# Optimization experiments

Measured on AMD Instinct MI355X. Metric: run time of the kernel, lower is better.

The kernel has to match this reference:

```python
"""One inference step (1 layer) of a hybrid decoder: parallel head groups of an HGRN2 gated linear recurrence and a chunked gMLP-style spatial-gating mixer, followed by a SwiGLU FFN. Sandwich RMSNorm and adaLN shift/scale/gate from a per-sequence conditioning vector wrap both sub-layers.

Inputs:
  x_prompt (BATCH, SEQ, D_MODEL), x_sample (DEC_BATCH, DEC_SEQ, D_MODEL)
  state_hgrn (DEPTH, DEC_BATCH, H_A, DK_A, DV_A): HGRN2 recurrent state after PAST_LEN tokens
  c_prompt (BATCH, D_MODEL), c_sample (DEC_BATCH, D_MODEL): conditioning vectors
  then the weights (leading DEPTH axis; lb_logits has DEPTH+1 rows).
Returns the tuple:
  y_prompt (BATCH, SEQ, D_MODEL)
  y_sample (DEC_BATCH, DEC_SEQ, D_MODEL)
  state_hgrn_prompt (DEPTH, BATCH, H_A, DK_A, DV_A)      final recurrent state of prompts
  state_hgrn_sample (DEPTH, DEC_BATCH, H_A, DK_A, DV_A)  updated recurrent state of samples
  state_cmlp_v_prompt (DEPTH, BATCH, R_p, H_B, DH_B)    normalised v rows of the chunk holding the last prompt token (R_p = 128 here)
  state_cmlp_v_sample (DEPTH, DEC_BATCH, DEC_SEQ, H_B, DH_B) normalised v rows of the new chunk started at PAST_LEN
"""
import jax, jax.numpy as jnp
from jax import lax

D_MODEL = 1024
BATCH = 8
SEQ = 2048
DEPTH = 1
DEC_BATCH = 128
DEC_SEQ = 8

D_MIX = D_MODEL
D_A = D_MIX // 2
D_B = D_MIX - D_A
H_A = 4
DK_A = D_A // H_A
DV_A = D_A // H_A
H_B = 4
DH_B = D_B // H_B
CMLP_CHUNK = 128
GLA_CHUNK = 64
D_FF = -(-8 * D_MODEL // (3 * 256)) * 256
N_IN = 4 * D_A + 2 * D_B
EPS = 1e-6


def rmsnorm(x, g):
    xf = x.astype(jnp.float32)
    y = xf * lax.rsqrt(jnp.mean(xf * xf, axis=-1, keepdims=True) + EPS)
    return (y * g.astype(jnp.float32)).astype(x.dtype)


def layernorm(x, g, b):
    xf = x.astype(jnp.float32)
    mu = jnp.mean(xf, axis=-1, keepdims=True)
    xc = xf - mu
    y = xc * lax.rsqrt(jnp.mean(xc * xc, axis=-1, keepdims=True) + EPS)
    return (y * g.astype(jnp.float32) + b.astype(jnp.float32)).astype(x.dtype)


def hgrn2_recurrence(q, logf, k, v, s0):
    """Per-token causal S_t = diag(f_t) S_{t-1} + k_t v_t^T, o_t = S_t^T q_t, evaluated blockwise.
    q, logf, k: (B, L, H, K); v: (B, L, H, V); s0: (B, H, K, V) float32."""
    B, L = q.shape[0], q.shape[1]
    C = GLA_CHUNK
    N = -(-L // C)
    pad = N * C - L
    padw = ((0, 0), (0, pad), (0, 0), (0, 0))
    q, logf, k, v = [jnp.pad(a.astype(jnp.float32), padw).reshape((B, N, C) + a.shape[2:])
                     for a in (q, logf, k, v)]
    b = jnp.cumsum(logf, axis=2)
    b_last = b[:, :, -1:]
    qd = q * jnp.exp(b)
    kd = k * jnp.exp(-b)
    causal = jnp.tril(jnp.ones((C, C), dtype=bool))
    scores = jnp.einsum('bnthk,bnshk->bnhts', qd, kd)
    scores = jnp.where(causal, scores, 0.0)
    o_intra = jnp.einsum('bnhts,bnshv->bnthv', scores, v)
    k_end = k * jnp.exp(b_last - b)
    ds = jnp.einsum('bnshk,bnshv->bnhkv', k_end, v)
    decay = jnp.exp(b_last[:, :, 0])

    def step(s, inp):
        d, dsn = inp
        return d[..., None] * s + dsn, s

    s_final, s_start = lax.scan(step, s0, (jnp.moveaxis(decay, 1, 0), jnp.moveaxis(ds, 1, 0)))
    s_start = jnp.moveaxis(s_start, 0, 1)
    o_inter = jnp.einsum('bnthk,bnhkv->bnthv', qd, s_start)
    o = (o_intra + o_inter).reshape(B, N * C, q.shape[3], v.shape[4])[:, :L]
    return o, s_final


def hgrn2_mixer(zq, zf, zi, zg, lb, gnorm_w, s0):
    B, L, _ = zq.shape
    q = zq.reshape(B, L, H_A, DK_A)
    lbh = lb.reshape(H_A, DK_A)
    f = lbh + (1.0 - lbh) * jax.nn.sigmoid(zf.reshape(B, L, H_A, DK_A).astype(jnp.float32))
    logf = jnp.log(f)
    k = 1.0 - f
    v = zi.reshape(B, L, H_A, DV_A)
    o, s_new = hgrn2_recurrence(q, logf, k, v, s0.astype(jnp.float32))
    o = rmsnorm(o, gnorm_w) * jax.nn.silu(zg.reshape(B, L, H_A, DV_A).astype(jnp.float32))
    return o.reshape(B, L, D_A).astype(zq.dtype), s_new


def chunk_mlp_mixer(zu, zv, ln_g, ln_b, w_s, b_s):
    """gMLP spatial gating within 128-position chunks, causal (lower-triangular W_s per group)."""
    B, L, _ = zu.shape
    C = CMLP_CHUNK
    u = jax.nn.gelu(zu).reshape(B, L, H_B, DH_B)
    v = layernorm(jax.nn.gelu(zv), ln_g, ln_b).reshape(B, L, H_B, DH_B)
    N = -(-L // C)
    pad = N * C - L
    vp = jnp.pad(v, ((0, 0), (0, pad), (0, 0), (0, 0))).reshape(B, N, C, H_B, DH_B)
    ws = jnp.where(jnp.tril(jnp.ones((C, C), dtype=bool)), w_s, 0.0)
    mixed = jnp.einsum('hts,bnshd->bnthd', ws, vp) + jnp.transpose(b_s)[None, None, :, :, None]
    mixed = mixed.reshape(B, N * C, H_B, DH_B)[:, :L]
    out = (u * mixed).reshape(B, L, D_B)
    v_rows = v[:, ((L - 1) // C) * C:]
    return out, v_rows


def decoder_layer(x, c, s0, lb, w_ada, b_ada, norm_pre_mix, norm_post_mix, w_in, gnorm_w,
                  ln_v_g, ln_v_b, w_spatial, b_spatial, w_out, norm_pre_ffn, norm_post_ffn,
                  w_gate, w_up, w_down):
    mod = (jax.nn.silu(c) @ w_ada + b_ada)[:, None, :]
    sh1, sc1, g1, sh2, sc2, g2 = jnp.split(mod, 6, axis=-1)
    h = rmsnorm(x, norm_pre_mix) * (1.0 + sc1) + sh1
    z = h @ w_in
    zq, zf, zi, zg, zu, zv = jnp.split(
        z, [D_A, 2 * D_A, 3 * D_A, 4 * D_A, 4 * D_A + D_B], axis=-1)
    oa, s_new = hgrn2_mixer(zq, zf, zi, zg, lb, gnorm_w, s0)
    ob, v_rows = chunk_mlp_mixer(zu, zv, ln_v_g, ln_v_b, w_spatial, b_spatial)
    m = jnp.concatenate([oa, ob], axis=-1) @ w_out
    x = x + g1 * rmsnorm(m, norm_post_mix)
    h2 = rmsnorm(x, norm_pre_ffn) * (1.0 + sc2) + sh2
    f = (jax.nn.silu(h2 @ w_gate) * (h2 @ w_up)) @ w_down
    x = x + g2 * rmsnorm(f, norm_post_ffn)
    return x, s_new, v_rows


def setup_inputs(seed: int = 0) -> dict:
    key = jax.random.key(seed)
    ks = jax.random.split(key, 24)

    def nrm(k, shape, s):
        return s * jax.random.normal(k, shape, jnp.float32)

    return {
        "x_prompt": nrm(ks[0], (BATCH, SEQ, D_MODEL), 1.0),
        "x_sample": nrm(ks[1], (DEC_BATCH, DEC_SEQ, D_MODEL), 1.0),
        "state_hgrn": nrm(ks[2], (DEPTH, DEC_BATCH, H_A, DK_A, DV_A), 0.5),
        "c_prompt": nrm(ks[3], (BATCH, D_MODEL), 1.0),
        "c_sample": nrm(ks[4], (DEC_BATCH, D_MODEL), 1.0),
        "lb_logits": nrm(ks[5], (DEPTH + 1, D_A), 0.1),
        "w_ada": nrm(ks[6], (DEPTH, D_MODEL, 6 * D_MODEL), 0.3 * D_MODEL ** -0.5),
        "b_ada": nrm(ks[7], (DEPTH, 6 * D_MODEL), 0.1),
        "norm_pre_mix": 1.0 + nrm(ks[8], (DEPTH, D_MODEL), 0.1),
        "norm_post_mix": 1.0 + nrm(ks[9], (DEPTH, D_MODEL), 0.1),
        "w_in": nrm(ks[10], (DEPTH, D_MODEL, N_IN), D_MODEL ** -0.5),
        "gnorm_w": 1.0 + nrm(ks[11], (DEPTH, DV_A), 0.1),
        "ln_v_g": 1.0 + nrm(ks[12], (DEPTH, D_B), 0.1),
        "ln_v_b": nrm(ks[13], (DEPTH, D_B), 0.1),
        "w_spatial": nrm(ks[14], (DEPTH, H_B, CMLP_CHUNK, CMLP_CHUNK), CMLP_CHUNK ** -0.5),
        "b_spatial": 1.0 + nrm(ks[15], (DEPTH, H_B, CMLP_CHUNK), 0.1),
        "w_out": nrm(ks[16], (DEPTH, D_MIX, D_MODEL), D_MIX ** -0.5),
        "norm_pre_ffn": 1.0 + nrm(ks[17], (DEPTH, D_MODEL), 0.1),
        "norm_post_ffn": 1.0 + nrm(ks[18], (DEPTH, D_MODEL), 0.1),
        "w_gate": nrm(ks[19], (DEPTH, D_MODEL, D_FF), D_MODEL ** -0.5),
        "w_up": nrm(ks[20], (DEPTH, D_MODEL, D_FF), D_MODEL ** -0.5),
        "w_down": nrm(ks[21], (DEPTH, D_FF, D_MODEL), D_FF ** -0.5),
    }


def reference(x_prompt, x_sample, state_hgrn, c_prompt, c_sample, lb_logits, w_ada, b_ada,
              norm_pre_mix, norm_post_mix, w_in, gnorm_w, ln_v_g, ln_v_b, w_spatial, b_spatial,
              w_out, norm_pre_ffn, norm_post_ffn, w_gate, w_up, w_down):
    lb_all = jnp.cumsum(jax.nn.softmax(lb_logits.astype(jnp.float32), axis=0), axis=0)
    xp, xs = x_prompt, x_sample
    s_p_list, s_s_list, v_p_list, v_s_list = [], [], [], []
    for l in range(DEPTH):
        params = (w_ada[l], b_ada[l], norm_pre_mix[l], norm_post_mix[l], w_in[l], gnorm_w[l],
                  ln_v_g[l], ln_v_b[l], w_spatial[l], b_spatial[l], w_out[l], norm_pre_ffn[l],
                  norm_post_ffn[l], w_gate[l], w_up[l], w_down[l])
        s0_prompt = jnp.zeros((xp.shape[0], H_A, DK_A, DV_A), jnp.float32)
        xp, sp, vp = decoder_layer(xp, c_prompt, s0_prompt, lb_all[l], *params)
        xs, ss, vs = decoder_layer(xs, c_sample, state_hgrn[l], lb_all[l], *params)
        s_p_list.append(sp.astype(x_prompt.dtype))
        s_s_list.append(ss.astype(state_hgrn.dtype))
        v_p_list.append(vp)
        v_s_list.append(vs)
    state_hgrn_prompt = jnp.stack(s_p_list)
    state_hgrn_sample = jnp.stack(s_s_list)
    state_cmlp_v_prompt = jnp.stack(v_p_list)
    state_cmlp_v_sample = jnp.stack(v_s_list)
    return (xp, xs, state_hgrn_prompt, state_hgrn_sample, state_cmlp_v_prompt, state_cmlp_v_sample)
```

## Files before the change

### kernel.hip

```cpp
#define MK_N_LAUNCHES 1
#include <hip/hip_runtime.h>
#include <hip/hip_cooperative_groups.h>
#include <cstdio>
#include <cstdint>
namespace pg8 {
#define PG8_LAS __attribute__((address_space(3)))
typedef unsigned short bf16_t;
typedef short bf16x8 __attribute__((ext_vector_type(8)));
typedef float f32x4 __attribute__((ext_vector_type(4)));
typedef unsigned u32x4 __attribute__((ext_vector_type(4)));
constexpr int BM = 256, BK = 64, HALF = 128, HTB = HALF * BK * 2  , STAGE_BYTES = 8 * HTB, NXCD = 8, WGM = 8;

__host__ __device__ __forceinline__ int lds_byte(int r, int c) { const int st = (r >> 4) * 2 + (c >> 5), rr = r & 15, cc = c & 31, ob = rr * 64 + cc * 2; return st * 1024 + (ob ^ (((ob >> 9) & 1) << 5)); }
__host__ __device__ __forceinline__ void stage_rc(int b, int& R, int& C) { const int st = b / 1024, sb = b % 1024, swz = sb ^ (((sb >> 9) & 1) << 5); R = (st >> 1) * 16 + swz / 64; C = (st & 1) * 32 + (swz % 64) / 2; }
__host__ __device__ __forceinline__ int perm32(int rho) { const int n = rho >> 4, i = rho & 15; return 8 * (i >> 2) + 4 * n + (i & 3); }

struct Unit { int pm, pn; };
struct Gemm { const bf16_t* A; const bf16_t* Bt; int M, N, K; };

struct StaticOrder {
    int nM, nN, nwg, G, c;
    __host__ __device__ void init(int M, int N, int G_, int c_) { nM = M / BM; nN = N / BM; nwg = nM * nN; G = G_; c = c_; }
    __host__ __device__ bool next(int i, Unit& u) const {
        const long L = (long)i * G + c; if (L >= nwg) return false;
        int wgid = (int)L; { const int q = nwg / NXCD, r = nwg % NXCD, xcd = wgid % NXCD, off = wgid / NXCD; wgid = (xcd < r ? xcd * (q + 1) : r * (q + 1) + (xcd - r) * q) + off; }
        const int nig = WGM * nN, gid = wgid / nig, fm = gid * WGM, gsz = (nM - fm) < WGM ? (nM - fm) : WGM;
        u.pm = fm + ((wgid % nig) % gsz); u.pn = (wgid % nig) / gsz; return true;
    }
    __device__ __forceinline__ void a_ready(const Unit&) const {}
    __device__ __forceinline__ void done(const Unit&) const {}
};
__device__ __forceinline__ unsigned cvt_pk_bf16(float lo, float hi) { unsigned r; asm volatile("v_cvt_pk_bf16_f32 %0, %1, %2" : "=v"(r) : "v"(lo), "v"(hi)); return r; }
struct EpiStore {
    static constexpr bool PERM = true, AFTER_DRAIN = false;
    bf16_t* O; int ldc;
    __device__ __forceinline__ void operator()(const f32x4 (&acc)[2][2][4][2], const Unit& u, int wr, int wc, int fr, int fq) const {
        const int row0 = u.pm * BM + wr * 64 + fr, col0 = u.pn * BM + wc * 32 + 8 * fq;
#pragma unroll
        for (int ai = 0; ai < 2; ++ai)
#pragma unroll
            for (int m = 0; m < 4; ++m) { bf16_t* rowp = O + (size_t)(row0 + ai * HALF + m * 16) * ldc + col0;
#pragma unroll
                for (int bj = 0; bj < 2; ++bj) { const f32x4 v0 = acc[ai][bj][m][0], v1 = acc[ai][bj][m][1];
                    u32x4 w; w.x = cvt_pk_bf16(v0[0], v0[1]); w.y = cvt_pk_bf16(v0[2], v0[3]); w.z = cvt_pk_bf16(v1[0], v1[1]); w.w = cvt_pk_bf16(v1[2], v1[3]);
                    *(u32x4*)(rowp + bj * HALF) = w; } }
    }
};
__device__ __forceinline__ float silu_f(float x) { return x * __builtin_amdgcn_rcpf(1.f + __expf(-x)); }
struct EpiSwiGLU {
    static constexpr bool PERM = true, AFTER_DRAIN = false;
    bf16_t* O; int ldc;
    __device__ __forceinline__ void operator()(const f32x4 (&acc)[2][2][4][2], const Unit& u, int wr, int wc, int fr, int fq) const {
        const int row0 = u.pm * BM + wr * 64 + fr, col0 = u.pn * HALF + wc * 32 + 8 * fq;
#pragma unroll
        for (int ai = 0; ai < 2; ++ai)
#pragma unroll
            for (int m = 0; m < 4; ++m) { bf16_t* rowp = O + (size_t)(row0 + ai * HALF + m * 16) * ldc + col0;
                const f32x4 g0 = acc[ai][0][m][0], g1 = acc[ai][0][m][1], u0 = acc[ai][1][m][0], u1 = acc[ai][1][m][1];
                u32x4 w;
                w.x = cvt_pk_bf16(silu_f(g0[0]) * u0[0], silu_f(g0[1]) * u0[1]); w.y = cvt_pk_bf16(silu_f(g0[2]) * u0[2], silu_f(g0[3]) * u0[3]);
                w.z = cvt_pk_bf16(silu_f(g1[0]) * u1[0], silu_f(g1[1]) * u1[1]); w.w = cvt_pk_bf16(silu_f(g1[2]) * u1[2], silu_f(g1[3]) * u1[3]);
                *(u32x4*)rowp = w; }
    }
};
template <class Epi, class Sched, bool ALIGN_EPI = false, bool SP2 = false>
__device__ __forceinline__ void gemm_phase(PG8_LAS unsigned char* lds, const Gemm g, const Sched& S, const Epi& E) {
    const int tid = threadIdx.x, wid = __builtin_amdgcn_readfirstlane(tid >> 6), lane = tid & 63, wr = wid >> 2, wc = wid & 3, fr = lane & 15, fq = lane >> 4;
    const int K = g.K, nt = K / BK;
    unsigned voffA[2], voffB[2];
#pragma unroll
    for (int i = 0; i < 2; ++i) { int R, C; stage_rc(tid * 16 + i * 8192, R, C); const int Rb = Epi::PERM ? ((R & ~31) + perm32(R & 31)) : R;
        voffA[i] = (unsigned)(R * K + C) * 2u; voffB[i] = (unsigned)(Rb * K + C) * 2u; }
    const size_t kstep = (size_t)(BK * 2);
    const size_t hstep = (size_t)HALF * K * 2;
    const size_t tstep = 2 * hstep;
    const unsigned ldsw = (unsigned)wid * 1024u;
    const int aoff = lds_byte(wr * 64 + fr, fq * 8), boff = lds_byte(wc * 32 + fr, fq * 8);
#define PG8_SA(b, h) (((b) * 2 + (h)) * HTB)
#define PG8_SB(b, h) ((4 + (b) * 2 + (h)) * HTB)
#define PG8_STAGE(bufoff, gbase, voff) do { _Pragma("unroll") for (int _i = 0; _i < 2; ++_i) \
        __builtin_amdgcn_global_load_lds((const unsigned*)((const char*)(gbase) + (voff)[_i]), (PG8_LAS unsigned*)(lds + (bufoff) + ldsw + _i * 8192), 16, 0, 0); } while (0)
#define PG8_LDA(dst, b, h) do { _Pragma("unroll") for (int m = 0; m < 4; ++m) _Pragma("unroll") for (int k = 0; k < 2; ++k) dst[m][k] = *(const PG8_LAS bf16x8*)(lds + PG8_SA(b, h) + aoff + m * 2048 + k * 1024); } while (0)
#define PG8_LDB(dst, b, h) do { _Pragma("unroll") for (int n = 0; n < 2; ++n) _Pragma("unroll") for (int k = 0; k < 2; ++k) dst[n][k] = *(const PG8_LAS bf16x8*)(lds + PG8_SB(b, h) + boff + n * 2048 + k * 1024); } while (0)
#define PG8_MMA(ai, bj, At, Bt) do { __builtin_amdgcn_s_setprio(1); _Pragma("unroll") for (int m = 0; m < 4; ++m) _Pragma("unroll") for (int n = 0; n < 2; ++n) _Pragma("unroll") for (int k = 0; k < 2; ++k) \
        acc[ai][bj][m][n] = __builtin_amdgcn_mfma_f32_16x16x32_bf16(Bt[n][k], At[m][k], acc[ai][bj][m][n], 0, 0, 0); __builtin_amdgcn_s_setprio(0); } while (0)
#define PG8_WAIT_V(n) asm volatile("s_waitcnt vmcnt(" #n ")" ::: "memory")
#define PG8_WAIT_L(n) asm volatile("s_waitcnt lgkmcnt(" #n ")" ::: "memory")
#define PG8_BAR __builtin_amdgcn_s_barrier()
#define PG8_SCHED __builtin_amdgcn_sched_barrier(0)
    Unit cur, nxt; int ui = 0;
    if (!S.next(0, cur)) return;
    f32x4 acc[2][2][4][2];
#pragma unroll
    for (int a = 0; a < 2; ++a)
#pragma unroll
        for (int b = 0; b < 2; ++b)
#pragma unroll
            for (int m = 0; m < 4; ++m)
#pragma unroll
                for (int n = 0; n < 2; ++n) acc[a][b][m][n] = (f32x4){0.f, 0.f, 0.f, 0.f};
    bf16x8 At[4][2], B0[2][2], B1[2][2];
    const char* cA = (const char*)g.A + (size_t)cur.pm * tstep; const char* cB = (const char*)g.Bt + (size_t)cur.pn * tstep;
    S.a_ready(cur);
    if constexpr (SP2) {
        PG8_STAGE(PG8_SB(0, 0), cB, voffB); PG8_STAGE(PG8_SB(0, 1), cB + hstep, voffB); PG8_STAGE(PG8_SA(0, 0), cA, voffA); PG8_STAGE(PG8_SA(0, 1), cA + hstep, voffA);
        if (wr == 1) PG8_BAR;
        PG8_WAIT_V(2); PG8_BAR;
        PG8_STAGE(PG8_SB(1, 0), cB + kstep, voffB); PG8_STAGE(PG8_SA(1, 0), cA + kstep, voffA); PG8_STAGE(PG8_SB(1, 1), cB + hstep + kstep, voffB);
        PG8_WAIT_V(6); PG8_BAR;
    } else {
        PG8_STAGE(PG8_SB(0, 0), cB, voffB); PG8_STAGE(PG8_SA(0, 0), cA, voffA); PG8_STAGE(PG8_SB(0, 1), cB + hstep, voffB); PG8_STAGE(PG8_SA(0, 1), cA + hstep, voffA);
        if (wr == 1) PG8_BAR;
        PG8_WAIT_V(4); PG8_BAR;
        PG8_STAGE(PG8_SB(1, 0), cB + kstep, voffB); PG8_STAGE(PG8_SA(1, 0), cA + kstep, voffA); PG8_STAGE(PG8_SB(1, 1), cB + hstep + kstep, voffB);
        PG8_WAIT_V(6); PG8_BAR;
    }
    for (;;) {
        const bool has_next = S.next(ui + 1, nxt);
        const char* nA = has_next ? (const char*)g.A + (size_t)nxt.pm * tstep : cA; const char* nB = has_next ? (const char*)g.Bt + (size_t)nxt.pn * tstep : cB;
        for (int t = 0; t < nt; t += 2) {
            const bool last = (t == nt - 2);
            const char* a1 = cA + (size_t)(t + 1) * kstep;
            const char* a2 = last ? nA : cA + (size_t)(t + 2) * kstep; const char* b2 = last ? nB : cB + (size_t)(t + 2) * kstep;
            const char* a3 = a2 + kstep; const char* b3 = b2 + kstep;
            if (last && has_next) S.a_ready(nxt);
            if constexpr (SP2) {
            PG8_LDB(B0, 0, 0); PG8_LDB(B1, 0, 1); PG8_SCHED; PG8_LDA(At, 0, 0); PG8_STAGE(PG8_SA(1, 1), a1 + hstep, voffA);
            PG8_WAIT_V(8); PG8_WAIT_L(0); PG8_BAR; PG8_MMA(0, 0, At, B0); PG8_MMA(0, 1, At, B1); PG8_BAR; PG8_SCHED;
            PG8_LDA(At, 0, 1); PG8_STAGE(PG8_SB(0, 0), b2, voffB); PG8_STAGE(PG8_SB(0, 1), b2 + hstep, voffB); PG8_STAGE(PG8_SA(0, 0), a2, voffA);
            PG8_WAIT_V(8); PG8_WAIT_L(0); PG8_BAR; PG8_MMA(1, 0, At, B0); PG8_MMA(1, 1, At, B1); PG8_BAR; PG8_SCHED;
            PG8_LDB(B0, 1, 0); PG8_LDB(B1, 1, 1); PG8_SCHED; PG8_LDA(At, 1, 0); PG8_STAGE(PG8_SA(0, 1), a2 + hstep, voffA);
            PG8_WAIT_V(8); PG8_WAIT_L(0); PG8_BAR; PG8_MMA(0, 0, At, B0); PG8_MMA(0, 1, At, B1); PG8_BAR; PG8_SCHED;
            PG8_LDA(At, 1, 1); PG8_STAGE(PG8_SB(1, 0), b3, voffB); PG8_STAGE(PG8_SB(1, 1), b3 + hstep, voffB); PG8_STAGE(PG8_SA(1, 0), a3, voffA);
            PG8_WAIT_V(8); PG8_WAIT_L(0); PG8_BAR; PG8_MMA(1, 0, At, B0); PG8_MMA(1, 1, At, B1); PG8_BAR; PG8_SCHED;
            } else {
            PG8_LDB(B0, 0, 0); PG8_SCHED; PG8_LDA(At, 0, 0); PG8_STAGE(PG8_SA(1, 1), a1 + hstep, voffA);
            PG8_WAIT_L(8); PG8_BAR; PG8_WAIT_L(0); PG8_MMA(0, 0, At, B0); PG8_BAR; PG8_SCHED;
            PG8_LDB(B1, 0, 1); PG8_STAGE(PG8_SB(0, 0), b2, voffB);
            PG8_BAR; PG8_WAIT_L(0); PG8_MMA(0, 1, At, B1); PG8_BAR;
            PG8_LDA(At, 0, 1); PG8_STAGE(PG8_SA(0, 0), a2, voffA);
            PG8_BAR; PG8_WAIT_L(0); PG8_MMA(1, 0, At, B0); PG8_BAR; PG8_SCHED;
            PG8_STAGE(PG8_SB(0, 1), b2 + hstep, voffB);
            PG8_WAIT_V(6); PG8_BAR; PG8_MMA(1, 1, At, B1); PG8_BAR;
            PG8_LDB(B0, 1, 0); PG8_SCHED; PG8_LDA(At, 1, 0); PG8_STAGE(PG8_SA(0, 1), a2 + hstep, voffA);
            PG8_WAIT_L(8); PG8_BAR; PG8_WAIT_L(0); PG8_MMA(0, 0, At, B0); PG8_BAR; PG8_SCHED;
            PG8_LDB(B1, 1, 1); PG8_STAGE(PG8_SB(1, 0), b3, voffB);
            PG8_BAR; PG8_WAIT_L(0); PG8_MMA(0, 1, At, B1); PG8_BAR;
            PG8_LDA(At, 1, 1); PG8_STAGE(PG8_SA(1, 0), a3, voffA);
            PG8_BAR; PG8_WAIT_L(0); PG8_MMA(1, 0, At, B0); PG8_BAR; PG8_SCHED;
            PG8_STAGE(PG8_SB(1, 1), b3 + hstep, voffB);
            PG8_WAIT_V(6); PG8_BAR; PG8_MMA(1, 1, At, B1); PG8_BAR;
            }
        }
        if constexpr (ALIGN_EPI) { if (wr == 0) PG8_BAR; }
        if constexpr (!Epi::AFTER_DRAIN) { E(acc, cur, wr, wc, fr, fq); S.done(cur); }
        if (!has_next) break;
#pragma unroll
        for (int a = 0; a < 2; ++a)
#pragma unroll
            for (int b = 0; b < 2; ++b)
#pragma unroll
                for (int m = 0; m < 4; ++m)
#pragma unroll
                    for (int n = 0; n < 2; ++n) acc[a][b][m][n] = (f32x4){0.f, 0.f, 0.f, 0.f};
        cur = nxt; cA = nA; cB = nB; ++ui;
        if constexpr (ALIGN_EPI) { if (wr == 1) PG8_BAR; }
    }
    PG8_WAIT_V(0);
    if constexpr (!ALIGN_EPI) { if (wr == 0) PG8_BAR; }
    PG8_BAR;
    if constexpr (Epi::AFTER_DRAIN) { E.fused(acc, cur, wr, wc, fr, fq, lds, wid, lane); S.done(cur); }
#undef PG8_SA
#undef PG8_SB
#undef PG8_STAGE
#undef PG8_LDA
#undef PG8_LDB
#undef PG8_MMA
#undef PG8_WAIT_V
#undef PG8_WAIT_L
#undef PG8_BAR
#undef PG8_SCHED
}
}

#define GAS __attribute__((address_space(1)))
#define LAS __attribute__((address_space(3)))
typedef unsigned short bf16;
typedef unsigned v4u __attribute__((ext_vector_type(4)));
typedef unsigned v2u __attribute__((ext_vector_type(2)));
typedef float f32x4 __attribute__((ext_vector_type(4)));
typedef short bf16x8 __attribute__((ext_vector_type(8)));
typedef GAS unsigned gu32;
#define RLX_AGENT __ATOMIC_RELAXED, __HIP_MEMORY_SCOPE_AGENT
#define LDS_WAIT() asm volatile("s_waitcnt lgkmcnt(0)" ::: "memory")
#define VM_WAIT() asm volatile("s_waitcnt vmcnt(0)" ::: "memory")
__device__ __forceinline__ unsigned f2bf(float f) { unsigned u = __builtin_bit_cast(unsigned, f); return (u + 0x7fffu + ((u >> 16) & 1u)) >> 16; }
__device__ __forceinline__ unsigned pk2(float lo, float hi) { return f2bf(lo) | (f2bf(hi) << 16); }
#define XB_TMO      128
#define XB_XCNT(j)  (256  + 64 * (j))
#define XB_XSUB(j)  (1280 + 64 * (j))
#define XB_XGEN(j)  (2304 + 64 * (j))
#define XB_TOP      3328
#define XB_TOPGEN   3392
#define XCD_BAR_WORDS 3456
#define XB_SPIN_CAP (1u << 18)

__device__ __forceinline__ unsigned xb_ld(unsigned* p)              { return __hip_atomic_load(p, __ATOMIC_RELAXED, __HIP_MEMORY_SCOPE_AGENT); }
__device__ __forceinline__ unsigned xb_add(unsigned* p, unsigned v) { return __hip_atomic_fetch_add(p, v, __ATOMIC_RELAXED, __HIP_MEMORY_SCOPE_AGENT); }
__device__ __forceinline__ unsigned xb_xcc_id() { return (unsigned)__builtin_amdgcn_s_getreg((3 << 11) | 20) & 0xFu; }
#define XB_SPIN(cond, bar) do { unsigned _sp = 0; while (cond) { __builtin_amdgcn_s_sleep(1); \
    if ((++_sp & 255u) == 0u) { if (xb_ld(&(bar)[XB_TMO])) break; if (_sp > XB_SPIN_CAP) { atomicAdd(&(bar)[XB_TMO], 1u); break; } } } } while (0)

struct XcdBarrier {
    unsigned* bar; unsigned x;
    volatile LAS unsigned* st;
};

__device__ __forceinline__ XcdBarrier xcd_barrier_post(unsigned* bar, volatile LAS unsigned* st) {
    XcdBarrier b; b.bar = bar; b.x = xb_xcc_id(); b.st = st;
    if (threadIdx.x == 0) (void)xb_add(&bar[XB_XCNT(b.x)], 1u);
    return b;
}
__device__ __forceinline__ void xcd_barrier_complete(unsigned* bar, unsigned x, unsigned& nloc, unsigned& nx) {
    const unsigned G = gridDim.x * gridDim.y * gridDim.z;
    unsigned sum, cnt, mine, sp = 0u;
    for (;;) {
        sum = 0u; cnt = 0u; mine = 0u;
#pragma unroll
        for (unsigned j = 0; j < 16; ++j) { const unsigned c = xb_ld(&bar[XB_XCNT(j)]); sum += c; cnt += (c > 0u) ? 1u : 0u; mine = (j == x) ? c : mine; }
        if (sum == G) break;
        __builtin_amdgcn_s_sleep(1);
        if ((++sp & 255u) == 0u) { if (xb_ld(&bar[XB_TMO])) break; if (sp > XB_SPIN_CAP) { atomicAdd(&bar[XB_TMO], 1u); break; } }
    }
    nloc = mine > 0u ? mine : 1u; nx = cnt > 0u ? cnt : 1u;
}

__device__ __forceinline__ void xcd_barrier(const XcdBarrier& b) {
    asm volatile("s_waitcnt vmcnt(0)" ::: "memory");
    __syncthreads();
    if (threadIdx.x == 0) {
        unsigned* bar = b.bar;
        __builtin_amdgcn_s_waitcnt(0);
        unsigned nloc = b.st[0], nx = b.st[1];
        if (nloc == 0u) { xcd_barrier_complete(bar, b.x, nloc, nx); b.st[0] = nloc; b.st[1] = nx; }
        const unsigned old = xb_add(&bar[XB_XSUB(b.x)], 1u);
        const unsigned gen = old / nloc;
        if (old + 1u == (gen + 1u) * nloc) {
            __builtin_amdgcn_fence(__ATOMIC_RELEASE, "agent");
            asm volatile("s_waitcnt vmcnt(0)" ::: "memory");
            const unsigned og = xb_add(&bar[XB_TOP], 1u);
            const unsigned tg = og / nx;
            if (og + 1u == (tg + 1u) * nx) xb_add(&bar[XB_TOPGEN], 1u);
            else XB_SPIN(xb_ld(&bar[XB_TOPGEN]) == tg, bar);
            __builtin_amdgcn_fence(__ATOMIC_ACQUIRE, "agent");
            xb_add(&bar[XB_XGEN(b.x)], 1u);
            asm volatile("s_waitcnt vmcnt(0)" ::: "memory");
        } else {
            XB_SPIN(xb_ld(&bar[XB_XGEN(b.x)]) == gen, bar);
            __builtin_amdgcn_fence(__ATOMIC_ACQUIRE, "agent");
            asm volatile("s_waitcnt vmcnt(0)" ::: "memory");
        }
    }
    __syncthreads();
}

namespace cg = cooperative_groups;
constexpr int NWAVES = 8, NTHR = 512;
constexpr int DM = 1024, NBP = 8, SEQ = 2048, NBS = 128, DSEQ = 8, MP = NBP * SEQ, MS = NBS * DSEQ, MT = MP + MS, NSEQ = NBP + NBS;
constexpr int NIN = 3072, DFF = 2816, NGU = 2 * DFF, NMOD = 6 * DM;
constexpr int ZQ = 0, ZF = 512, ZI = 1024, ZG = 1536, ZU = 2048, ZV = 2560;
constexpr float EPS = 1e-6f;
constexpr size_t O_Y = 0, O_SP = (size_t)MT * DM, O_SS = O_SP + (size_t)NBP * 4 * 16384, O_VP = O_SS + (size_t)NBS * 4 * 16384, O_VS = O_VP + (size_t)NBP * 128 * 512;
constexpr size_t MiB = 1u << 20;
constexpr size_t OUT_QD = 0, OUT_OI = 16 * MiB;
constexpr size_t WS_CTL = 0, CTL_ZERO_BYTES = 64 * 1024;
constexpr size_t WS_WIN = 1 * MiB, WS_WOUT = 7 * MiB, WS_WGU = 9 * MiB, WS_WDN = 20 * MiB, WS_MOD = 26 * MiB, WS_SC = 30 * MiB, WS_DEC = 31 * MiB;
constexpr size_t WS_H = 32 * MiB, WS_Z = 66 * MiB, WS_DS = 168 * MiB, WS_END = 232 * MiB;
constexpr size_t WS_ACT = WS_Z, WS_MB = WS_DS, WS_FB = WS_DS;
static_assert(WS_WDN + (size_t)DM * DFF * 2 <= WS_MOD && WS_MOD + (size_t)NSEQ * NMOD * 4 <= WS_SC && WS_H + (size_t)MT * DM * 2 <= WS_Z && WS_Z + (size_t)MT * NIN * 2 <= WS_DS, "ws map");
static_assert(WS_ACT + (size_t)MT * DFF * 2 <= WS_DS && WS_DS + (size_t)1024 * 16384 * 4 <= WS_END, "ws map 2");
constexpr int CW_BAR = 4096;
constexpr int RING_BYTES = 131072, LDSCTL_OFF = RING_BYTES, MISC_OFF = LDSCTL_OFF + 320, LDS_BYTES = 147456;
constexpr int NPH = 12;
#ifndef MK_N_LAUNCHES
#define MK_N_LAUNCHES 1
#endif

__device__ __forceinline__ float wave_sum(float v) {
#pragma unroll
    for (int o = 1; o < 64; o <<= 1) v += __shfl_xor(v, o);
    return v;
}
__device__ __forceinline__ float bflo(unsigned u) { return __uint_as_float(u << 16); }
__device__ __forceinline__ float bfhi(unsigned u) { return __uint_as_float(u & 0xffff0000u); }
__device__ __forceinline__ float rcp_f(float x) { return __builtin_amdgcn_rcpf(x); }
__device__ __forceinline__ float sigm_f(float x) { return rcp_f(1.f + __expf(-x)); }
__device__ __forceinline__ float silu2_f(float x) { return x * sigm_f(x); }
__device__ __forceinline__ float gelu_f(float x) { return x * sigm_f(1.5957691216057308f * (x + 0.044715f * x * x * x)); }
__device__ __forceinline__ bf16x8 pack8(f32x4 a, f32x4 b) { v4u t; t.x = pg8::cvt_pk_bf16(a[0], a[1]); t.y = pg8::cvt_pk_bf16(a[2], a[3]); t.z = pg8::cvt_pk_bf16(b[0], b[1]); t.w = pg8::cvt_pk_bf16(b[2], b[3]); return __builtin_bit_cast(bf16x8, t); }
#define MFMA16(a, b, c) __builtin_amdgcn_mfma_f32_16x16x32_bf16((a), (b), (c), 0, 0, 0)

struct Args { const float* in[22]; float* out; unsigned char* ws; int ph_lo, ph_hi, use_cg, pad; };
struct Ctx { LAS unsigned char* lds; int tid, lane, wave, vcu, G; };

__device__ __forceinline__ void transpose_item(const float* W, int K, int N, bf16* WT, int kb, int n0, int drow0, LAS float* scr, int lane) {
    const int k0 = 64 * kb;
#pragma unroll 8
    for (int i = 0; i < 32; ++i) { const int kk = 2 * i + (lane >> 5); scr[kk * 33 + (lane & 31)] = W[(size_t)(k0 + kk) * N + n0 + (lane & 31)]; }
    LDS_WAIT(); asm volatile("" ::: "memory");
    const int c = lane & 7;
#pragma unroll
    for (int j = 0; j < 4; ++j) { const int n = (lane >> 3) + 8 * j; const LAS float* s = scr + (8 * c) * 33 + n;
        v4u o; o.x = pk2(s[0 * 33], s[1 * 33]); o.y = pk2(s[2 * 33], s[3 * 33]); o.z = pk2(s[4 * 33], s[5 * 33]); o.w = pk2(s[6 * 33], s[7 * 33]);
        *(v4u*)(WT + (size_t)(drow0 + n) * K + k0 + 8 * c) = o; }
    LDS_WAIT(); asm volatile("" ::: "memory");
}
__device__ __forceinline__ void phase_p0(const Args& a, const Ctx& C) {
    unsigned char* ws = a.ws;
    { bf16* SC = (bf16*)(ws + WS_SC); const float* cp = a.in[3]; const float* cs = a.in[4];
      for (int e = C.vcu * NTHR + C.tid; e < 144 * DM; e += C.G * NTHR) { const int r = e >> 10; float v = 0.f;
          if (r < NBP) v = silu2_f(cp[e]); else if (r < NSEQ) v = silu2_f(cs[e - NBP * DM]);
          SC[e] = (bf16)f2bf(v); } }
    LAS float* scr = (LAS float*)(C.lds + C.wave * 16384);
    const int gw = C.vcu * NWAVES + C.wave, NGW = C.G * NWAVES;
    constexpr int I_IN = 16 * 96, I_OUT = 16 * 32, I_G = 16 * 88, I_D = 44 * 32, NITEMS = I_IN + I_OUT + 2 * I_G + I_D;
    for (int it = gw; it < NITEMS; it += NGW) {
        int r = it;
        if (r < I_IN) { const int kb = r / 96, n0 = 32 * (r % 96); transpose_item(a.in[10], DM, NIN, (bf16*)(ws + WS_WIN), kb, n0, n0, scr, C.lane); continue; } r -= I_IN;
        if (r < I_OUT) { const int kb = r / 32, n0 = 32 * (r % 32); transpose_item(a.in[16], DM, DM, (bf16*)(ws + WS_WOUT), kb, n0, n0, scr, C.lane); continue; } r -= I_OUT;
        if (r < I_G) { const int kb = r / 88, n0 = 32 * (r % 88); transpose_item(a.in[19], DM, DFF, (bf16*)(ws + WS_WGU), kb, n0, 256 * (n0 >> 7) + (n0 & 127), scr, C.lane); continue; } r -= I_G;
        if (r < I_G) { const int kb = r / 88, n0 = 32 * (r % 88); transpose_item(a.in[20], DM, DFF, (bf16*)(ws + WS_WGU), kb, n0, 256 * (n0 >> 7) + 128 + (n0 & 127), scr, C.lane); continue; } r -= I_G;
        { const int kb = r / 32, n0 = 32 * (r % 32); transpose_item(a.in[21], DFF, DM, (bf16*)(ws + WS_WDN), kb, n0, n0, scr, C.lane); }
    }
}
__device__ __forceinline__ void phase_mod(const Args& a, const Ctx& C) {
    const bf16* SC = (const bf16*)(a.ws + WS_SC); const float* wada = a.in[6]; const float* bada = a.in[7]; float* MOD = (float*)(a.ws + WS_MOD);
    const int i = C.lane & 15, kq = C.lane >> 4;
    LAS f32x4* RED = (LAS f32x4*)C.lds;
    for (int strip = C.vcu; strip < NMOD / 16; strip += C.G) {
        const int n0 = strip * 16;
        f32x4 acc[9];
#pragma unroll
        for (int rb = 0; rb < 9; ++rb) acc[rb] = (f32x4){0.f, 0.f, 0.f, 0.f};
#pragma unroll 2
        for (int kk = 0; kk < 4; ++kk) {
            const int k0 = (C.wave * 4 + kk) * 32 + kq * 8;
            const float* wp = wada + (size_t)k0 * NMOD + n0 + i;
            f32x4 w0, w1;
            w0[0] = wp[0]; w0[1] = wp[(size_t)NMOD]; w0[2] = wp[(size_t)2 * NMOD]; w0[3] = wp[(size_t)3 * NMOD];
            w1[0] = wp[(size_t)4 * NMOD]; w1[1] = wp[(size_t)5 * NMOD]; w1[2] = wp[(size_t)6 * NMOD]; w1[3] = wp[(size_t)7 * NMOD];
            const bf16x8 af = pack8(w0, w1);
#pragma unroll
            for (int rb = 0; rb < 9; ++rb) { const bf16x8 bfr = *(const bf16x8*)(SC + (size_t)(rb * 16 + i) * DM + k0); acc[rb] = MFMA16(af, bfr, acc[rb]); }
        }
#pragma unroll
        for (int rb = 0; rb < 9; ++rb) RED[(C.wave * 9 + rb) * 64 + C.lane] = acc[rb];
        __syncthreads();
        for (int slot = C.tid; slot < 9 * 64; slot += NTHR) { const int rb = slot >> 6, ln = slot & 63, r = rb * 16 + (ln & 15), n = n0 + (ln >> 4) * 4;
            f32x4 sum = *(const f32x4*)(bada + n);
#pragma unroll
            for (int ww = 0; ww < 8; ++ww) sum += RED[(ww * 9 + rb) * 64 + ln];
            if (r < NSEQ) *(f32x4*)(MOD + (size_t)r * NMOD + n) = sum; }
        __syncthreads();
    }
}
__device__ __forceinline__ const float* xrow_ptr(const Args& a, int m) { return m < MP ? a.in[0] + (size_t)m * DM : a.in[1] + (size_t)(m - MP) * DM; }
__device__ __forceinline__ int seq_of(int m) { return m < MP ? (m >> 11) : NBP + ((m - MP) >> 3); }
__device__ __forceinline__ void store4bf(bf16* p, f32x4 v) { v2u o; o.x = pg8::cvt_pk_bf16(v[0], v[1]); o.y = pg8::cvt_pk_bf16(v[2], v[3]); *(v2u*)p = o; }
__device__ __forceinline__ f32x4 load4bf(const bf16* p) { const v2u w = *(const v2u*)p; return (f32x4){bflo(w.x), bfhi(w.x), bflo(w.y), bfhi(w.y)}; }
__device__ __forceinline__ void phase_p1(const Args& a, const Ctx& C) {
    const float* MOD = (const float*)(a.ws + WS_MOD); bf16* H = (bf16*)(a.ws + WS_H); const float* npm = a.in[8];
    for (int m = C.vcu * NWAVES + C.wave; m < MT; m += C.G * NWAVES) {
        const float* xr = xrow_ptr(a, m); const float* md = MOD + (size_t)seq_of(m) * NMOD;
        f32x4 v[4]; float ss = 0.f;
#pragma unroll
        for (int j = 0; j < 4; ++j) { v[j] = *(const f32x4*)(xr + 4 * C.lane + 256 * j); ss += (v[j][0] * v[j][0] + v[j][1] * v[j][1]) + (v[j][2] * v[j][2] + v[j][3] * v[j][3]); }
        const float rs = rsqrtf(wave_sum(ss) * (1.f / DM) + EPS);
#pragma unroll
        for (int j = 0; j < 4; ++j) { const int c = 4 * C.lane + 256 * j;
            const f32x4 g = *(const f32x4*)(npm + c), sh = *(const f32x4*)(md + c), sc = *(const f32x4*)(md + DM + c);
            store4bf(H + (size_t)m * DM + c, v[j] * rs * g * (sc + 1.f) + sh); }
    }
}
__device__ __forceinline__ void phase_p5(const Args& a, const Ctx& C) {
    const float* MOD = (const float*)(a.ws + WS_MOD); bf16* H = (bf16*)(a.ws + WS_H); const bf16* MB = (const bf16*)(a.ws + WS_MB);
    const float* npost = a.in[9]; const float* npre = a.in[17];
    for (int m = C.vcu * NWAVES + C.wave; m < MT; m += C.G * NWAVES) {
        const float* xr = xrow_ptr(a, m); const float* md = MOD + (size_t)seq_of(m) * NMOD;
        f32x4 mv[4]; float ss = 0.f;
#pragma unroll
        for (int j = 0; j < 4; ++j) { mv[j] = load4bf(MB + (size_t)m * DM + 4 * C.lane + 256 * j); ss += (mv[j][0] * mv[j][0] + mv[j][1] * mv[j][1]) + (mv[j][2] * mv[j][2] + mv[j][3] * mv[j][3]); }
        const float rs = rsqrtf(wave_sum(ss) * (1.f / DM) + EPS);
        f32x4 x1[4]; float ss2 = 0.f;
#pragma unroll
        for (int j = 0; j < 4; ++j) { const int c = 4 * C.lane + 256 * j;
            const f32x4 xv = *(const f32x4*)(xr + c), g = *(const f32x4*)(npost + c), g1 = *(const f32x4*)(md + 2 * DM + c);
            x1[j] = xv + g1 * (mv[j] * rs * g);
            *(f32x4*)(a.out + O_Y + (size_t)m * DM + c) = x1[j];
            ss2 += (x1[j][0] * x1[j][0] + x1[j][1] * x1[j][1]) + (x1[j][2] * x1[j][2] + x1[j][3] * x1[j][3]); }
        const float rs2 = rsqrtf(wave_sum(ss2) * (1.f / DM) + EPS);
#pragma unroll
        for (int j = 0; j < 4; ++j) { const int c = 4 * C.lane + 256 * j;
            const f32x4 g = *(const f32x4*)(npre + c), sh = *(const f32x4*)(md + 3 * DM + c), sc = *(const f32x4*)(md + 4 * DM + c);
            store4bf(H + (size_t)m * DM + c, x1[j] * rs2 * g * (sc + 1.f) + sh); }
    }
}
__device__ __forceinline__ void phase_p8(const Args& a, const Ctx& C) {
    const float* MOD = (const float*)(a.ws + WS_MOD); const bf16* FB = (const bf16*)(a.ws + WS_FB); const float* npf = a.in[18];
    for (int m = C.vcu * NWAVES + C.wave; m < MT; m += C.G * NWAVES) {
        const float* md = MOD + (size_t)seq_of(m) * NMOD;
        f32x4 fv[4]; float ss = 0.f;
#pragma unroll
        for (int j = 0; j < 4; ++j) { fv[j] = load4bf(FB + (size_t)m * DM + 4 * C.lane + 256 * j); ss += (fv[j][0] * fv[j][0] + fv[j][1] * fv[j][1]) + (fv[j][2] * fv[j][2] + fv[j][3] * fv[j][3]); }
        const float rs = rsqrtf(wave_sum(ss) * (1.f / DM) + EPS);
#pragma unroll
        for (int j = 0; j < 4; ++j) { const int c = 4 * C.lane + 256 * j; float* op = a.out + O_Y + (size_t)m * DM + c;
            const f32x4 x1 = *(const f32x4*)op, g = *(const f32x4*)(npf + c), g2 = *(const f32x4*)(md + 5 * DM + c);
            *(f32x4*)op = x1 + g2 * (fv[j] * rs * g); }
    }
}
constexpr int A_LF = 0, A_LFS = 132, A_PT = 33792, A_QD = 35840, A_KD = 53248, A_KET = 70656, A_VT = 89088, A_PP = 107520, A_LB = 116736;
__device__ __forceinline__ void unpack16(const v4u a, const v4u b, float (&z)[16]) {
    z[0] = bflo(a.x); z[1] = bfhi(a.x); z[2] = bflo(a.y); z[3] = bfhi(a.y); z[4] = bflo(a.z); z[5] = bfhi(a.z); z[6] = bflo(a.w); z[7] = bfhi(a.w);
    z[8] = bflo(b.x); z[9] = bfhi(b.x); z[10] = bflo(b.y); z[11] = bfhi(b.y); z[12] = bflo(b.z); z[13] = bfhi(b.z); z[14] = bflo(b.w); z[15] = bfhi(b.w);
}
__device__ __forceinline__ void hgrn_pass_a(const Args& a, const Ctx& C, int item) {
    const bf16* Z = (const bf16*)(a.ws + WS_Z); float* DS = (float*)(a.ws + WS_DS); float* DEC = (float*)(a.ws + WS_DEC);
    bf16* QDG = (bf16*)((unsigned char*)a.out + OUT_QD); float* OI = (float*)((unsigned char*)a.out + OUT_OI);
    const float* lbl = a.in[5];
    const int bh = item >> 5, n = item & 31, b = bh >> 2, h = bh & 3, tok0 = b * SEQ + n * 64;
    LAS unsigned char* lds = C.lds; LAS float* LF = (LAS float*)(lds + A_LF); LAS float* PT = (LAS float*)(lds + A_PT); LAS float* LB = (LAS float*)(lds + A_LB);
    const int tid = C.tid, w = C.wave, i = C.lane & 15, kq = C.lane >> 4;
    if (tid < 128) { const float l0 = lbl[h * 128 + tid], l1 = lbl[512 + h * 128 + tid]; LB[tid] = rcp_f(1.f + __expf(l1 - l0)); }
    __syncthreads();
    const int t = tid >> 3, c0 = (tid & 7) * 16;
    const bf16* zrow = Z + (size_t)(tok0 + t) * NIN + h * 128 + c0;
    float kk[16];
    const v4u f0 = *(const v4u*)(zrow + ZF), f1 = *(const v4u*)(zrow + ZF + 8);
    const v4u q0 = *(const v4u*)(zrow + ZQ), q1 = *(const v4u*)(zrow + ZQ + 8), i0 = *(const v4u*)(zrow + ZI), i1 = *(const v4u*)(zrow + ZI + 8);
    { float z[16]; unpack16(f0, f1, z);
#pragma unroll
      for (int j = 0; j < 16; ++j) { const float lb = LB[c0 + j], sg = sigm_f(z[j]); const float f = lb + (1.f - lb) * sg; kk[j] = (1.f - lb) * (1.f - sg); LF[t * A_LFS + c0 + j] = __logf(f); } }
    __syncthreads();
    { const int k = tid & 127, part = tid >> 7; float run = 0.f;
#pragma unroll
      for (int r = 0; r < 16; ++r) { LAS float* p = LF + (part * 16 + r) * A_LFS + k; run += *p; *p = run; }
      PT[part * 128 + k] = run; }
    __syncthreads();
    { const int k = tid & 127, part = tid >> 7;
      const float off = (part > 0 ? PT[k] : 0.f) + (part > 1 ? PT[128 + k] : 0.f) + (part > 2 ? PT[256 + k] : 0.f);
      if (part > 0) {
#pragma unroll
          for (int r = 0; r < 16; ++r) LF[(part * 16 + r) * A_LFS + k] += off; } }
    __syncthreads();
    { float q[16]; unpack16(q0, q1, q);
      float qd[16], kd[16], ke[16];
#pragma unroll
      for (int j = 0; j < 16; ++j) { const float bb = LF[t * A_LFS + c0 + j], bl = LF[63 * A_LFS + c0 + j];
          qd[j] = q[j] * __expf(bb); kd[j] = kk[j] * __expf(-bb); ke[j] = kk[j] * __expf(bl - bb);
          if (t == 63) DEC[(size_t)item * 128 + c0 + j] = __expf(bl); }
      v4u o0, o1;
      o0.x = pg8::cvt_pk_bf16(qd[0], qd[1]); o0.y = pg8::cvt_pk_bf16(qd[2], qd[3]); o0.z = pg8::cvt_pk_bf16(qd[4], qd[5]); o0.w = pg8::cvt_pk_bf16(qd[6], qd[7]);
      o1.x = pg8::cvt_pk_bf16(qd[8], qd[9]); o1.y = pg8::cvt_pk_bf16(qd[10], qd[11]); o1.z = pg8::cvt_pk_bf16(qd[12], qd[13]); o1.w = pg8::cvt_pk_bf16(qd[14], qd[15]);
      *(LAS v4u*)(lds + A_QD + t * 272 + c0 * 2) = o0; *(LAS v4u*)(lds + A_QD + t * 272 + c0 * 2 + 16) = o1;
      bf16* qg = QDG + (size_t)(tok0 + t) * 512 + h * 128 + c0; *(v4u*)qg = o0; *(v4u*)(qg + 8) = o1;
      o0.x = pg8::cvt_pk_bf16(kd[0], kd[1]); o0.y = pg8::cvt_pk_bf16(kd[2], kd[3]); o0.z = pg8::cvt_pk_bf16(kd[4], kd[5]); o0.w = pg8::cvt_pk_bf16(kd[6], kd[7]);
      o1.x = pg8::cvt_pk_bf16(kd[8], kd[9]); o1.y = pg8::cvt_pk_bf16(kd[10], kd[11]); o1.z = pg8::cvt_pk_bf16(kd[12], kd[13]); o1.w = pg8::cvt_pk_bf16(kd[14], kd[15]);
      *(LAS v4u*)(lds + A_KD + t * 272 + c0 * 2) = o0; *(LAS v4u*)(lds + A_KD + t * 272 + c0 * 2 + 16) = o1;
      const unsigned vi[8] = {i0.x, i0.y, i0.z, i0.w, i1.x, i1.y, i1.z, i1.w};
#pragma unroll
      for (int j = 0; j < 16; ++j) {
          *(LAS unsigned short*)(lds + A_KET + (c0 + j) * 144 + t * 2) = (unsigned short)f2bf(ke[j]);
          *(LAS unsigned short*)(lds + A_VT + (c0 + j) * 144 + t * 2) = (unsigned short)((j & 1) ? (vi[j >> 1] >> 16) : (vi[j >> 1] & 0xffffu)); } }
    __syncthreads();
    { const int tb = w >> 1;
#pragma unroll
      for (int e = 0; e < 2; ++e) { const int sb = 2 * (w & 1) + e; f32x4 acc = (f32x4){0.f, 0.f, 0.f, 0.f};
#pragma unroll
          for (int ks = 0; ks < 4; ++ks) { const bf16x8 A = *(const LAS bf16x8*)(lds + A_KD + (16 * sb + i) * 272 + (ks * 32 + kq * 8) * 2), B = *(const LAS bf16x8*)(lds + A_QD + (16 * tb + i) * 272 + (ks * 32 + kq * 8) * 2);
              acc = MFMA16(A, B, acc); }
          const int tt = 16 * tb + i, s0 = 16 * sb + kq * 4;
          v2u o; o.x = pg8::cvt_pk_bf16(s0 <= tt ? acc[0] : 0.f, s0 + 1 <= tt ? acc[1] : 0.f); o.y = pg8::cvt_pk_bf16(s0 + 2 <= tt ? acc[2] : 0.f, s0 + 3 <= tt ? acc[3] : 0.f);
          *(LAS v2u*)(lds + A_PP + tt * 144 + s0 * 2) = o; } }
    { bf16x8 A2[2];
#pragma unroll
      for (int sc = 0; sc < 2; ++sc) A2[sc] = *(const LAS bf16x8*)(lds + A_KET + (16 * w + i) * 144 + (sc * 32 + kq * 8) * 2);
#pragma unroll
      for (int vb = 0; vb < 8; ++vb) { f32x4 acc = (f32x4){0.f, 0.f, 0.f, 0.f};
#pragma unroll
          for (int sc = 0; sc < 2; ++sc) { const bf16x8 B = *(const LAS bf16x8*)(lds + A_VT + (16 * vb + i) * 144 + (sc * 32 + kq * 8) * 2); acc = MFMA16(A2[sc], B, acc); }
          *(f32x4*)(DS + (size_t)item * 16384 + (16 * vb + i) * 128 + 16 * w + kq * 4) = acc; } }
    __syncthreads();
    { bf16x8 A3[2];
#pragma unroll
      for (int sc = 0; sc < 2; ++sc) A3[sc] = *(const LAS bf16x8*)(lds + A_VT + (16 * w + i) * 144 + (sc * 32 + kq * 8) * 2);
#pragma unroll
      for (int tb = 0; tb < 4; ++tb) { f32x4 acc = (f32x4){0.f, 0.f, 0.f, 0.f};
#pragma unroll
          for (int sc = 0; sc < 2; ++sc) { const bf16x8 B = *(const LAS bf16x8*)(lds + A_PP + (16 * tb + i) * 144 + (sc * 32 + kq * 8) * 2); acc = MFMA16(A3[sc], B, acc); }
          *(f32x4*)(OI + (size_t)(tok0 + 16 * tb + i) * 512 + h * 128 + 16 * w + kq * 4) = acc; } }
    __syncthreads();
}
__device__ __forceinline__ void hgrn_sample(const Args& a, const Ctx& C, int item) {
    const bf16* Z = (const bf16*)(a.ws + WS_Z); bf16* H = (bf16*)(a.ws + WS_H); const float* lbl = a.in[5]; const float* gnw = a.in[11];
    const int b = item >> 2, h = item & 3, m0 = MP + b * DSEQ, tid = C.tid;
    LAS float* F8 = (LAS float*)C.lds; LAS float* K8 = F8 + 1024; LAS float* Q8 = F8 + 2048; LAS float* V8 = F8 + 3072; LAS float* OP = F8 + 4096;
    const int v = tid & 127, kp = tid >> 7;
    const size_t sbase = ((size_t)item * 128 + kp * 32) * 128 + v;
    const float* s0 = a.in[2] + sbase;
    float S[32];
#pragma unroll
    for (int r = 0; r < 32; ++r) S[r] = s0[(size_t)r * 128];
    for (int idx = tid; idx < 1024; idx += NTHR) { const int t = idx >> 7, k = idx & 127; const bf16* zr = Z + (size_t)(m0 + t) * NIN + h * 128 + k;
        const float l0 = lbl[h * 128 + k], l1 = lbl[512 + h * 128 + k], lb = rcp_f(1.f + __expf(l1 - l0));
        const float sg = sigm_f(bflo(zr[ZF])); F8[idx] = lb + (1.f - lb) * sg; K8[idx] = (1.f - lb) * (1.f - sg); Q8[idx] = bflo(zr[ZQ]); V8[idx] = bflo(zr[ZI]); }
    __syncthreads();
#pragma unroll 1
    for (int t = 0; t < DSEQ; ++t) { const float vt = V8[t * 128 + v]; float o = 0.f;
#pragma unroll
        for (int r4 = 0; r4 < 8; ++r4) { const f32x4 f = *(const LAS f32x4*)(F8 + t * 128 + kp * 32 + r4 * 4), kx = *(const LAS f32x4*)(K8 + t * 128 + kp * 32 + r4 * 4), qx = *(const LAS f32x4*)(Q8 + t * 128 + kp * 32 + r4 * 4);
#pragma unroll
            for (int e = 0; e < 4; ++e) { S[r4 * 4 + e] = f[e] * S[r4 * 4 + e] + kx[e] * vt; o += S[r4 * 4 + e] * qx[e]; } }
        OP[(t * 4 + kp) * 128 + v] = o; }
    float* so = a.out + O_SS + sbase;
#pragma unroll
    for (int r = 0; r < 32; ++r) so[(size_t)r * 128] = S[r];
    __syncthreads();
    { const int t = C.wave, l = C.lane;
      const float o0 = (OP[(t * 4 + 0) * 128 + l] + OP[(t * 4 + 1) * 128 + l]) + (OP[(t * 4 + 2) * 128 + l] + OP[(t * 4 + 3) * 128 + l]);
      const float o1 = (OP[(t * 4 + 0) * 128 + 64 + l] + OP[(t * 4 + 1) * 128 + 64 + l]) + (OP[(t * 4 + 2) * 128 + 64 + l] + OP[(t * 4 + 3) * 128 + 64 + l]);
      const float rs = rsqrtf(wave_sum(o0 * o0 + o1 * o1) * (1.f / 128.f) + EPS);
      const bf16* zg = Z + (size_t)(m0 + t) * NIN + ZG + h * 128; bf16* hp = H + (size_t)(m0 + t) * DM + h * 128;
      hp[l] = (bf16)f2bf(o0 * rs * gnw[l] * silu2_f(bflo(zg[l]))); hp[64 + l] = (bf16)f2bf(o1 * rs * gnw[64 + l] * silu2_f(bflo(zg[64 + l]))); }
    __syncthreads();
}
__device__ __forceinline__ void cmlp_prompt(const Args& a, const Ctx& C, int item) {
    const bf16* Z = (const bf16*)(a.ws + WS_Z); bf16* H = (bf16*)(a.ws + WS_H);
    const float* lng = a.in[12]; const float* lnb = a.in[13]; const float* wsp = a.in[14]; const float* bsp = a.in[15];
    const int g = item & 3, c = (item >> 2) & 15, b = item >> 6, tok0 = b * SEQ + c * 128;
    LAS unsigned char* lds = C.lds; const int tid = C.tid, w = C.wave, i = C.lane & 15, kq = C.lane >> 4;
    const int t = 16 * w + i, nks = (w >> 1) + 1;
    bf16x8 Bf[4]; v2u zuv[8]; float bs;
    { const float* wr = wsp + (size_t)g * 16384 + (size_t)t * 128 + kq * 8;
#pragma unroll
      for (int ks = 0; ks < 4; ++ks) { f32x4 b0 = (f32x4){0.f, 0.f, 0.f, 0.f}, b1 = b0;
          if (ks < nks) { b0 = *(const f32x4*)(wr + ks * 32); b1 = *(const f32x4*)(wr + ks * 32 + 4); }
          const int sb = ks * 32 + kq * 8;
#pragma unroll
          for (int e = 0; e < 4; ++e) { b0[e] = (sb + e <= t) ? b0[e] : 0.f; b1[e] = (sb + 4 + e <= t) ? b1[e] : 0.f; }
          Bf[ks] = pack8(b0, b1); }
      bs = bsp[g * 128 + t];
      const bf16* zu = Z + (size_t)(tok0 + t) * NIN + ZU + g * 128 + kq * 4;
#pragma unroll
      for (int db = 0; db < 8; ++db) zuv[db] = *(const v2u*)(zu + 16 * db); }
    { const int s = tid >> 2, part = tid & 3;
      const bf16* zr = Z + (size_t)(tok0 + s) * NIN + ZV + part * 128; float s1 = 0.f, s2 = 0.f;
#pragma unroll 4
      for (int q = 0; q < 16; ++q) { const v4u wv = *(const v4u*)(zr + q * 8); const unsigned u4[4] = {wv.x, wv.y, wv.z, wv.w};
#pragma unroll
          for (int e = 0; e < 4; ++e) { const float x0 = gelu_f(bflo(u4[e])), x1 = gelu_f(bfhi(u4[e])); s1 += x0 + x1; s2 += x0 * x0 + x1 * x1; } }
      s1 += __shfl_xor(s1, 1); s2 += __shfl_xor(s2, 1); s1 += __shfl_xor(s1, 2); s2 += __shfl_xor(s2, 2);
      const float mean = s1 * (1.f / 512.f), var = fmaxf(s2 * (1.f / 512.f) - mean * mean, 0.f), rstd = rsqrtf(var + EPS);
      const bf16* zr2 = Z + (size_t)(tok0 + s) * NIN + ZV + g * 128 + part * 32;
      float* vout = a.out + O_VP + ((size_t)(b * 128 + s)) * 512 + g * 128 + part * 32;
#pragma unroll
      for (int q = 0; q < 4; ++q) { const v4u wv = *(const v4u*)(zr2 + q * 8); const unsigned u4[4] = {wv.x, wv.y, wv.z, wv.w};
          const int d0 = part * 32 + q * 8; float vv[8];
#pragma unroll
          for (int e = 0; e < 4; ++e) { vv[2 * e] = gelu_f(bflo(u4[e])); vv[2 * e + 1] = gelu_f(bfhi(u4[e])); }
          const f32x4 ga = *(const f32x4*)(lng + g * 128 + d0), gb = *(const f32x4*)(lng + g * 128 + d0 + 4), ba = *(const f32x4*)(lnb + g * 128 + d0), bb = *(const f32x4*)(lnb + g * 128 + d0 + 4);
#pragma unroll
          for (int e = 0; e < 8; ++e) { vv[e] = (vv[e] - mean) * rstd * (e < 4 ? ga[e & 3] : gb[e & 3]) + (e < 4 ? ba[e & 3] : bb[e & 3]);
              *(LAS unsigned short*)(lds + (d0 + e) * 272 + s * 2) = (unsigned short)f2bf(vv[e]); }
          if (c == 15) { *(f32x4*)(vout + q * 8) = (f32x4){vv[0], vv[1], vv[2], vv[3]}; *(f32x4*)(vout + q * 8 + 4) = (f32x4){vv[4], vv[5], vv[6], vv[7]}; } } }
    __syncthreads();
    { f32x4 acc[8];
#pragma unroll
      for (int db = 0; db < 8; ++db) acc[db] = (f32x4){0.f, 0.f, 0.f, 0.f};
#pragma unroll
      for (int ks = 0; ks < 4; ++ks) if (ks < nks) {
#pragma unroll
          for (int db = 0; db < 8; ++db) { const bf16x8 A = *(const LAS bf16x8*)(lds + (16 * db + i) * 272 + (ks * 32 + kq * 8) * 2); acc[db] = MFMA16(A, Bf[ks], acc[db]); } }
      bf16* hp = H + (size_t)(tok0 + t) * DM + 512 + g * 128 + kq * 4;
#pragma unroll
      for (int db = 0; db < 8; ++db) { const f32x4 u = (f32x4){bflo(zuv[db].x), bfhi(zuv[db].x), bflo(zuv[db].y), bfhi(zuv[db].y)};
          store4bf(hp + 16 * db, (f32x4){gelu_f(u[0]) * (acc[db][0] + bs), gelu_f(u[1]) * (acc[db][1] + bs), gelu_f(u[2]) * (acc[db][2] + bs), gelu_f(u[3]) * (acc[db][3] + bs)}); } }
    __syncthreads();
}
__device__ __forceinline__ void cmlp_sample(const Args& a, const Ctx& C, int b) {
    const bf16* Z = (const bf16*)(a.ws + WS_Z); bf16* H = (bf16*)(a.ws + WS_H);
    const float* lng = a.in[12]; const float* lnb = a.in[13]; const float* wsp = a.in[14]; const float* bsp = a.in[15];
    const int m0 = MP + b * DSEQ, t = C.wave, c0 = C.lane * 8, g = c0 >> 7;
    LAS float* VS = (LAS float*)C.lds;
    const bf16* zr = Z + (size_t)(m0 + t) * NIN;
    const v4u zv = *(const v4u*)(zr + ZV + c0), zu = *(const v4u*)(zr + ZU + c0);
    const f32x4 lg0 = *(const f32x4*)(lng + c0), lg1 = *(const f32x4*)(lng + c0 + 4), lb0 = *(const f32x4*)(lnb + c0), lb1 = *(const f32x4*)(lnb + c0 + 4);
    float x[8] = {gelu_f(bflo(zv.x)), gelu_f(bfhi(zv.x)), gelu_f(bflo(zv.y)), gelu_f(bfhi(zv.y)), gelu_f(bflo(zv.z)), gelu_f(bfhi(zv.z)), gelu_f(bflo(zv.w)), gelu_f(bfhi(zv.w))};
    float s1 = 0.f, s2 = 0.f;
#pragma unroll
    for (int e = 0; e < 8; ++e) { s1 += x[e]; s2 += x[e] * x[e]; }
    s1 = wave_sum(s1); s2 = wave_sum(s2);
    const float mean = s1 * (1.f / 512.f), var = fmaxf(s2 * (1.f / 512.f) - mean * mean, 0.f), rstd = rsqrtf(var + EPS);
    f32x4 v0, v1;
#pragma unroll
    for (int e = 0; e < 4; ++e) { v0[e] = (x[e] - mean) * rstd * lg0[e] + lb0[e]; v1[e] = (x[4 + e] - mean) * rstd * lg1[e] + lb1[e]; }
    float* vo = a.out + O_VS + ((size_t)(b * DSEQ + t)) * 512 + c0; *(f32x4*)vo = v0; *(f32x4*)(vo + 4) = v1;
    *(LAS f32x4*)(VS + t * 512 + c0) = v0; *(LAS f32x4*)(VS + t * 512 + c0 + 4) = v1;
    __syncthreads();
    const float bs = bsp[g * 128 + t];
    f32x4 m0v = (f32x4){bs, bs, bs, bs}, m1v = m0v;
    const float* wrow = wsp + (size_t)g * 16384 + t * 128;
    for (int s = 0; s <= t; ++s) { const float w = wrow[s]; m0v += w * *(const LAS f32x4*)(VS + s * 512 + c0); m1v += w * *(const LAS f32x4*)(VS + s * 512 + c0 + 4); }
    v4u o;
    o.x = pg8::cvt_pk_bf16(gelu_f(bflo(zu.x)) * m0v[0], gelu_f(bfhi(zu.x)) * m0v[1]); o.y = pg8::cvt_pk_bf16(gelu_f(bflo(zu.y)) * m0v[2], gelu_f(bfhi(zu.y)) * m0v[3]);
    o.z = pg8::cvt_pk_bf16(gelu_f(bflo(zu.z)) * m1v[0], gelu_f(bfhi(zu.z)) * m1v[1]); o.w = pg8::cvt_pk_bf16(gelu_f(bflo(zu.w)) * m1v[2], gelu_f(bfhi(zu.w)) * m1v[3]);
    *(v4u*)(H + (size_t)(m0 + t) * DM + 512 + c0) = o;
    __syncthreads();
}
__device__ __forceinline__ void phase_m1(const Args& a, const Ctx& C) {
    constexpr int N_A = NBP * 4 * 32, N_S = NBS * 4, N_C = NBP * 16 * 4, N_D = NBS;
    for (int it = C.vcu; it < N_A + N_S + N_C + N_D; it += C.G) {
        if (it < N_A) hgrn_pass_a(a, C, it);
        else if (it < N_A + N_S) hgrn_sample(a, C, it - N_A);
        else if (it < N_A + N_S + N_C) cmlp_prompt(a, C, it - N_A - N_S);
        else cmlp_sample(a, C, it - N_A - N_S - N_C);
    }
}
__device__ __forceinline__ void phase_m2(const Args& a, const Ctx& C) {
    float* DS = (float*)(a.ws + WS_DS); const float* DEC = (const float*)(a.ws + WS_DEC);
    for (int e = C.vcu * NTHR + C.tid; e < 32 * 4096; e += C.G * NTHR) {
        const int bh = e >> 12, idx = e & 4095, v = idx >> 5, k4 = (idx & 31) * 4;
        f32x4 S = (f32x4){0.f, 0.f, 0.f, 0.f};
        float* p = DS + (size_t)bh * 32 * 16384 + v * 128 + k4; const float* dp = DEC + (size_t)bh * 32 * 128 + k4;
#pragma unroll 8
        for (int n = 0; n < 32; ++n) { const f32x4 ds = *(const f32x4*)(p + (size_t)n * 16384), dc = *(const f32x4*)(dp + n * 128);
            *(f32x4*)(p + (size_t)n * 16384) = S; S = dc * S + ds; }
        float* so = a.out + O_SP + (size_t)bh * 16384 + v;
#pragma unroll
        for (int c = 0; c < 4; ++c) so[(size_t)(k4 + c) * 128] = S[c];
    }
}
__device__ __forceinline__ void hgrn_pass_c(const Args& a, const Ctx& C, int item) {
    const bf16* Z = (const bf16*)(a.ws + WS_Z); bf16* H = (bf16*)(a.ws + WS_H); const float* DS = (const float*)(a.ws + WS_DS);
    const bf16* QDG = (const bf16*)((unsigned char*)a.out + OUT_QD); const float* OI = (const float*)((unsigned char*)a.out + OUT_OI); const float* gnw = a.in[11];
    const int bh = item >> 5, n = item & 31, b = bh >> 2, h = bh & 3, tok0 = b * SEQ + n * 64;
    const int w = C.wave, tb = w & 3, vh = w >> 2, i = C.lane & 15, kq = C.lane >> 4;
    f32x4 acc[4];
#pragma unroll
    for (int vb = 0; vb < 4; ++vb) acc[vb] = (f32x4){0.f, 0.f, 0.f, 0.f};
    const int t = 16 * tb + i;
    const bf16* qp = QDG + (size_t)(tok0 + t) * 512 + h * 128 + kq * 8;
    const float* sp = DS + (size_t)item * 16384 + (size_t)(64 * vh + i) * 128 + kq * 8;
    f32x4 oi[4], gwv[4]; v2u zgv[4];
#pragma unroll
    for (int vb = 0; vb < 4; ++vb) { const int v0 = 64 * vh + 16 * vb + kq * 4; oi[vb] = *(const f32x4*)(OI + (size_t)(tok0 + t) * 512 + h * 128 + v0);
        gwv[vb] = *(const f32x4*)(gnw + v0); zgv[vb] = *(const v2u*)(Z + (size_t)(tok0 + t) * NIN + ZG + h * 128 + v0); }
#pragma unroll
    for (int ks = 0; ks < 4; ++ks) { const bf16x8 B = *(const bf16x8*)(qp + ks * 32);
#pragma unroll
        for (int vb = 0; vb < 4; ++vb) { const float* p = sp + vb * 16 * 128 + ks * 32; const bf16x8 A = pack8(*(const f32x4*)p, *(const f32x4*)(p + 4)); acc[vb] = MFMA16(A, B, acc[vb]); } }
    float ss = 0.f; f32x4 o[4];
#pragma unroll
    for (int vb = 0; vb < 4; ++vb) { o[vb] = acc[vb] + oi[vb];
        ss += (o[vb][0] * o[vb][0] + o[vb][1] * o[vb][1]) + (o[vb][2] * o[vb][2] + o[vb][3] * o[vb][3]); }
    ss += __shfl_xor(ss, 16); ss += __shfl_xor(ss, 32);
    LAS float* SS = (LAS float*)C.lds;
    if (C.lane < 16) SS[w * 16 + C.lane] = ss;
    __syncthreads();
    const float rs = rsqrtf((SS[w * 16 + i] + SS[(w ^ 4) * 16 + i]) * (1.f / 128.f) + EPS);
#pragma unroll
    for (int vb = 0; vb < 4; ++vb) { const int v0 = 64 * vh + 16 * vb + kq * 4; const f32x4 gw = gwv[vb], zg = (f32x4){bflo(zgv[vb].x), bfhi(zgv[vb].x), bflo(zgv[vb].y), bfhi(zgv[vb].y)};
        store4bf(H + (size_t)(tok0 + t) * DM + h * 128 + v0, (f32x4){o[vb][0] * rs * gw[0] * silu2_f(zg[0]), o[vb][1] * rs * gw[1] * silu2_f(zg[1]), o[vb][2] * rs * gw[2] * silu2_f(zg[2]), o[vb][3] * rs * gw[3] * silu2_f(zg[3])}); }
    __syncthreads();
}
__device__ __forceinline__ void phase_m3(const Args& a, const Ctx& C) {
    for (int it = C.vcu; it < NBP * 4 * 32; it += C.G) hgrn_pass_c(a, C, it);
}

__global__ void __launch_bounds__(NTHR, 2) mk_fwd(Args args) {
    extern __shared__ __attribute__((aligned(16))) unsigned char lds_raw[];
    Ctx C;
    C.lds = (LAS unsigned char*)lds_raw;
    C.tid = threadIdx.x; C.lane = C.tid & 63; C.wave = __builtin_amdgcn_readfirstlane(C.tid >> 6);
    C.G = gridDim.x; { const int bx = blockIdx.x; C.vcu = (C.G % 8 == 0) ? (bx % 8) * (C.G / 8) + bx / 8 : bx; }
    volatile LAS unsigned* MISC = (volatile LAS unsigned*)(C.lds + MISC_OFF);
    for (int u = C.tid; u < (LDS_BYTES - LDSCTL_OFF) / 4; u += NTHR) ((LAS unsigned*)(C.lds + LDSCTL_OFF))[u] = 0u;
    __syncthreads();
    unsigned* barw = (unsigned*)(args.ws + WS_CTL) + CW_BAR;
    const int lo = args.ph_lo, hi = args.ph_hi;
    const bool multi = (hi - lo) > 1;
    XcdBarrier bar; bar.bar = barw; bar.x = 0; bar.st = nullptr;
    if (multi) bar = xcd_barrier_post(barw, MISC + 8);
    if (args.use_cg) cg::this_grid().sync();
#define IN(k) (lo <= (k) && (k) < hi)
#define SEAM(k) do { if (IN(k) && IN((k) + 1)) xcd_barrier(bar); } while (0)
    bf16* H = (bf16*)(args.ws + WS_H); bf16* Zb = (bf16*)(args.ws + WS_Z);
    if (IN(0)) { phase_p0(args, C); SEAM(0); }
    if (IN(1)) { phase_mod(args, C); SEAM(1); }
    if (IN(2)) { phase_p1(args, C); SEAM(2); }
    if (IN(3)) { pg8::Gemm g{H, (const bf16*)(args.ws + WS_WIN), MT, NIN, DM}; pg8::StaticOrder S; S.init(MT, NIN, C.G, (int)blockIdx.x);
        pg8::EpiStore E{Zb, NIN};
        pg8::gemm_phase<pg8::EpiStore, pg8::StaticOrder, true, true>(C.lds, g, S, E); SEAM(3); }
    if (IN(4)) { phase_m1(args, C); SEAM(4); }
    if (IN(5)) { phase_m2(args, C); SEAM(5); }
    if (IN(6)) { phase_m3(args, C); SEAM(6); }
    if (IN(7)) { pg8::Gemm g{H, (const bf16*)(args.ws + WS_WOUT), MT, DM, DM}; pg8::StaticOrder S; S.init(MT, DM, C.G, (int)blockIdx.x);
        pg8::EpiStore E{(bf16*)(args.ws + WS_MB), DM};
        pg8::gemm_phase<pg8::EpiStore, pg8::StaticOrder, true, true>(C.lds, g, S, E); SEAM(7); }
    if (IN(8)) { phase_p5(args, C); SEAM(8); }
    if (IN(9)) { pg8::Gemm g{H, (const bf16*)(args.ws + WS_WGU), MT, NGU, DM}; pg8::StaticOrder S; S.init(MT, NGU, C.G, (int)blockIdx.x);
        pg8::EpiSwiGLU E{(bf16*)(args.ws + WS_ACT), DFF};
        pg8::gemm_phase<pg8::EpiSwiGLU, pg8::StaticOrder, true, true>(C.lds, g, S, E); SEAM(9); }
    if (IN(10)) { pg8::Gemm g{(const bf16*)(args.ws + WS_ACT), (const bf16*)(args.ws + WS_WDN), MT, DM, DFF}; pg8::StaticOrder S; S.init(MT, DM, C.G, (int)blockIdx.x);
        pg8::EpiStore E{(bf16*)(args.ws + WS_FB), DM};
        pg8::gemm_phase<pg8::EpiStore, pg8::StaticOrder, true, true>(C.lds, g, S, E); SEAM(10); }
    if (IN(11)) { phase_p8(args, C); }
#undef IN
#undef SEAM
}

extern "C" void kernel_launch(void* const* d_in, const int* in_sizes, int n_in, void* d_out, int out_size, void* d_ws, size_t ws_size, hipStream_t stream) {
    static int grid = 0;
    if (grid == 0) {
        if (n_in != 22 || ws_size < WS_END) { fprintf(stderr, "kernel_launch: unexpected inputs (n_in %d, ws %zu)\n", n_in, ws_size); grid = -1; return; }
        int dev = 0, cus = 0, per_cu = 0;
        if (hipGetDevice(&dev) != hipSuccess || hipDeviceGetAttribute(&cus, hipDeviceAttributeMultiprocessorCount, dev) != hipSuccess) { grid = -1; return; }
        if (hipFuncSetAttribute((const void*)mk_fwd, hipFuncAttributeMaxDynamicSharedMemorySize, LDS_BYTES) != hipSuccess) { fprintf(stderr, "kernel_launch: hipFuncSetAttribute failed\n"); grid = -1; return; }
        if (hipOccupancyMaxActiveBlocksPerMultiprocessor(&per_cu, (const void*)mk_fwd, NTHR, LDS_BYTES) != hipSuccess || per_cu < 1) { fprintf(stderr, "kernel_launch: occupancy query says %d\n", per_cu); per_cu = 1; }
        (void)hipGetLastError();
        grid = cus;
    }
    if (grid < 0) return;
    (void)hipMemsetAsync((char*)d_ws + WS_CTL, 0, CTL_ZERO_BYTES, stream);
    Args a{};
    for (int i = 0; i < 22; ++i) a.in[i] = (const float*)d_in[i];
    a.out = (float*)d_out; a.ws = (unsigned char*)d_ws; a.use_cg = 0; a.pad = 0;
#if MK_N_LAUNCHES == 1
    a.ph_lo = 0; a.ph_hi = NPH;
    void* kargs[] = {&a};
    hipError_t e = hipLaunchCooperativeKernel((const void*)mk_fwd, dim3(grid), dim3(NTHR), kargs, LDS_BYTES, stream);
    if (e != hipSuccess) fprintf(stderr, "kernel_launch: cooperative launch failed: %s (grid %d)\n", hipGetErrorString(e), grid);
#else
    for (int p = 0; p < NPH; ++p) { a.ph_lo = p; a.ph_hi = p + 1; hipLaunchKernelGGL(mk_fwd, dim3(grid), dim3(NTHR), LDS_BYTES, stream, a); }
#endif
}
```

Baseline: 848.5 us.

## Split-K decode-row tiles in out/down GEMMs and prefetch rows in norm phases

Adds a SplitOrder scheduler. For the out-projection and FFN down GEMMs it runs the prompt row tiles as full-K units, and splits the decode row tiles along K into partial units that write fp32 partial sums to a new workspace region. The following norm phases add those partials back together. The norm phases (p1, p5, p8) now prefetch the next row into registers while the current row is processed. The HGRN output pass is reorganised so each wave handles all four 16-token blocks, with double-buffered LDS scratch, and the weight transpose batches its global loads into registers first. The aim is better load balance at the GEMM tail and more hidden memory latency, at the cost of extra fp32 partial traffic, a larger workspace requirement and more register pressure.

```diff
diff --git a/kernel.hip b/kernel.hip
--- a/kernel.hip
+++ b/kernel.hip
@@ -15,27 +15,51 @@
 __host__ __device__ __forceinline__ void stage_rc(int b, int& R, int& C) { const int st = b / 1024, sb = b % 1024, swz = sb ^ (((sb >> 9) & 1) << 5); R = (st >> 1) * 16 + swz / 64; C = (st & 1) * 32 + (swz % 64) / 2; }
 __host__ __device__ __forceinline__ int perm32(int rho) { const int n = rho >> 4, i = rho & 15; return 8 * (i >> 2) + 4 * n + (i & 3); }
 
-struct Unit { int pm, pn; };
+struct Unit { int pm, pn, kt0, nt, part; };
 struct Gemm { const bf16_t* A; const bf16_t* Bt; int M, N, K; };
 
 struct StaticOrder {
     int nM, nN, nwg, G, c;
-    __host__ __device__ void init(int M, int N, int G_, int c_) { nM = M / BM; nN = N / BM; nwg = nM * nN; G = G_; c = c_; }
+    int ntf;
+    __host__ __device__ void init(int M, int N, int K, int G_, int c_) { nM = M / BM; nN = N / BM; nwg = nM * nN; G = G_; c = c_; ntf = K / BK; }
     __host__ __device__ bool next(int i, Unit& u) const {
         const long L = (long)i * G + c; if (L >= nwg) return false;
         int wgid = (int)L; { const int q = nwg / NXCD, r = nwg % NXCD, xcd = wgid % NXCD, off = wgid / NXCD; wgid = (xcd < r ? xcd * (q + 1) : r * (q + 1) + (xcd - r) * q) + off; }
         const int nig = WGM * nN, gid = wgid / nig, fm = gid * WGM, gsz = (nM - fm) < WGM ? (nM - fm) : WGM;
-        u.pm = fm + ((wgid % nig) % gsz); u.pn = (wgid % nig) / gsz; return true;
+        u.pm = fm + ((wgid % nig) % gsz); u.pn = (wgid % nig) / gsz; u.kt0 = 0; u.nt = ntf; u.part = -1; return true;
     }
     __device__ __forceinline__ void a_ready(const Unit&) const {}
     __device__ __forceinline__ void done(const Unit&) const {}
 };
+struct SplitOrder {
+    StaticOrder full; int nMf, nMr, nN, KS, ntp, nfull, npart;
+    __host__ __device__ void init(int Mfull, int Mrest, int N, int K, int ntp_, int G_, int c_) { full.init(Mfull, N, K, G_, c_); nMf = Mfull / BM; nMr = Mrest / BM; nN = N / BM; ntp = ntp_; KS = (K / BK) / ntp_; nfull = nMf * nN; npart = nMr * nN * KS; }
+    __host__ __device__ bool next(int i, Unit& u) const {
+        const long L = (long)i * full.G + full.c;
+        if (L < nfull) return full.next(i, u);
+        const int Lp = (int)(L - nfull); if (Lp >= npart) return false;
+        const int ks = Lp % KS, tile = Lp / KS; u.pm = nMf + tile % nMr; u.pn = tile / nMr; u.kt0 = ks * ntp; u.nt = ntp; u.part = ks; return true;
+    }
+    __device__ __forceinline__ void a_ready(const Unit&) const {}
+    __device__ __forceinline__ void done(const Unit&) const {}
+};
+
 __device__ __forceinline__ unsigned cvt_pk_bf16(float lo, float hi) { unsigned r; asm volatile("v_cvt_pk_bf16_f32 %0, %1, %2" : "=v"(r) : "v"(lo), "v"(hi)); return r; }
 struct EpiStore {
     static constexpr bool PERM = true, AFTER_DRAIN = false;
-    bf16_t* O; int ldc;
+    bf16_t* O; int ldc; float* P; int prow0, prows;
     __device__ __forceinline__ void operator()(const f32x4 (&acc)[2][2][4][2], const Unit& u, int wr, int wc, int fr, int fq) const {
         const int row0 = u.pm * BM + wr * 64 + fr, col0 = u.pn * BM + wc * 32 + 8 * fq;
+        if (u.part >= 0) {
+            float* pb = P + ((size_t)u.part * prows + (row0 - prow0)) * ldc + col0;
+#pragma unroll
+            for (int ai = 0; ai < 2; ++ai)
+#pragma unroll
+                for (int m = 0; m < 4; ++m) { float* rowp = pb + (size_t)(ai * HALF + m * 16) * ldc;
+#pragma unroll
+                    for (int bj = 0; bj < 2; ++bj) { *(f32x4*)(rowp + bj * HALF) = acc[ai][bj][m][0]; *(f32x4*)(rowp + bj * HALF + 4) = acc[ai][bj][m][1]; } }
+            return;
+        }
 #pragma unroll
         for (int ai = 0; ai < 2; ++ai)
 #pragma unroll
@@ -66,7 +90,7 @@
 template <class Epi, class Sched, bool ALIGN_EPI = false, bool SP2 = false>
 __device__ __forceinline__ void gemm_phase(PG8_LAS unsigned char* lds, const Gemm g, const Sched& S, const Epi& E) {
     const int tid = threadIdx.x, wid = __builtin_amdgcn_readfirstlane(tid >> 6), lane = tid & 63, wr = wid >> 2, wc = wid & 3, fr = lane & 15, fq = lane >> 4;
-    const int K = g.K, nt = K / BK;
+    const int K = g.K; int nt = K / BK;
     unsigned voffA[2], voffB[2];
 #pragma unroll
     for (int i = 0; i < 2; ++i) { int R, C; stage_rc(tid * 16 + i * 8192, R, C); const int Rb = Epi::PERM ? ((R & ~31) + perm32(R & 31)) : R;
@@ -100,7 +124,8 @@
 #pragma unroll
                 for (int n = 0; n < 2; ++n) acc[a][b][m][n] = (f32x4){0.f, 0.f, 0.f, 0.f};
     bf16x8 At[4][2], B0[2][2], B1[2][2];
-    const char* cA = (const char*)g.A + (size_t)cur.pm * tstep; const char* cB = (const char*)g.Bt + (size_t)cur.pn * tstep;
+    nt = cur.nt;
+    const char* cA = (const char*)g.A + (size_t)cur.pm * tstep + (size_t)cur.kt0 * kstep; const char* cB = (const char*)g.Bt + (size_t)cur.pn * tstep + (size_t)cur.kt0 * kstep;
     S.a_ready(cur);
     if constexpr (SP2) {
         PG8_STAGE(PG8_SB(0, 0), cB, voffB); PG8_STAGE(PG8_SB(0, 1), cB + hstep, voffB); PG8_STAGE(PG8_SA(0, 0), cA, voffA); PG8_STAGE(PG8_SA(0, 1), cA + hstep, voffA);
@@ -117,7 +142,7 @@
     }
     for (;;) {
         const bool has_next = S.next(ui + 1, nxt);
-        const char* nA = has_next ? (const char*)g.A + (size_t)nxt.pm * tstep : cA; const char* nB = has_next ? (const char*)g.Bt + (size_t)nxt.pn * tstep : cB;
+        const char* nA = has_next ? (const char*)g.A + (size_t)nxt.pm * tstep + (size_t)nxt.kt0 * kstep : cA; const char* nB = has_next ? (const char*)g.Bt + (size_t)nxt.pn * tstep + (size_t)nxt.kt0 * kstep : cB;
         for (int t = 0; t < nt; t += 2) {
             const bool last = (t == nt - 2);
             const char* a1 = cA + (size_t)(t + 1) * kstep;
@@ -163,7 +188,7 @@
                 for (int m = 0; m < 4; ++m)
 #pragma unroll
                     for (int n = 0; n < 2; ++n) acc[a][b][m][n] = (f32x4){0.f, 0.f, 0.f, 0.f};
-        cur = nxt; cA = nA; cB = nB; ++ui;
+        cur = nxt; cA = nA; cB = nB; ++ui; nt = cur.nt;
         if constexpr (ALIGN_EPI) { if (wr == 1) PG8_BAR; }
     }
     PG8_WAIT_V(0);
@@ -276,9 +301,9 @@
 constexpr size_t WS_CTL = 0, CTL_ZERO_BYTES = 64 * 1024;
 constexpr size_t WS_WIN = 1 * MiB, WS_WOUT = 7 * MiB, WS_WGU = 9 * MiB, WS_WDN = 20 * MiB, WS_MOD = 26 * MiB, WS_SC = 30 * MiB, WS_DEC = 31 * MiB;
 constexpr size_t WS_H = 32 * MiB, WS_Z = 66 * MiB, WS_DS = 168 * MiB, WS_END = 232 * MiB;
-constexpr size_t WS_ACT = WS_Z, WS_MB = WS_DS, WS_FB = WS_DS;
+constexpr size_t WS_ACT = WS_Z, WS_MB = WS_DS, WS_FB = WS_DS, WS_PART = 208 * MiB;
 static_assert(WS_WDN + (size_t)DM * DFF * 2 <= WS_MOD && WS_MOD + (size_t)NSEQ * NMOD * 4 <= WS_SC && WS_H + (size_t)MT * DM * 2 <= WS_Z && WS_Z + (size_t)MT * NIN * 2 <= WS_DS, "ws map");
-static_assert(WS_ACT + (size_t)MT * DFF * 2 <= WS_DS && WS_DS + (size_t)1024 * 16384 * 4 <= WS_END, "ws map 2");
+static_assert(WS_FB + (size_t)MT * DM * 2 <= WS_PART && WS_PART + (size_t)11 * MS * DM * 4 <= 256 * MiB && WS_ACT + (size_t)MT * DFF * 2 <= WS_DS && WS_DS + (size_t)1024 * 16384 * 4 <= WS_END, "ws map 2");
 constexpr int CW_BAR = 4096;
 constexpr int RING_BYTES = 131072, LDSCTL_OFF = RING_BYTES, MISC_OFF = LDSCTL_OFF + 320, LDS_BYTES = 147456;
 constexpr int NPH = 12;
@@ -305,8 +330,11 @@
 
 __device__ __forceinline__ void transpose_item(const float* W, int K, int N, bf16* WT, int kb, int n0, int drow0, LAS float* scr, int lane) {
     const int k0 = 64 * kb;
-#pragma unroll 8
-    for (int i = 0; i < 32; ++i) { const int kk = 2 * i + (lane >> 5); scr[kk * 33 + (lane & 31)] = W[(size_t)(k0 + kk) * N + n0 + (lane & 31)]; }
+    float tv[32];
+#pragma unroll
+    for (int i = 0; i < 32; ++i) tv[i] = W[(size_t)(k0 + 2 * i + (lane >> 5)) * N + n0 + (lane & 31)];
+#pragma unroll
+    for (int i = 0; i < 32; ++i) scr[(2 * i + (lane >> 5)) * 33 + (lane & 31)] = tv[i];
     LDS_WAIT(); asm volatile("" ::: "memory");
     const int c = lane & 7;
 #pragma unroll
@@ -368,13 +396,25 @@
 __device__ __forceinline__ int seq_of(int m) { return m < MP ? (m >> 11) : NBP + ((m - MP) >> 3); }
 __device__ __forceinline__ void store4bf(bf16* p, f32x4 v) { v2u o; o.x = pg8::cvt_pk_bf16(v[0], v[1]); o.y = pg8::cvt_pk_bf16(v[2], v[3]); *(v2u*)p = o; }
 __device__ __forceinline__ f32x4 load4bf(const bf16* p) { const v2u w = *(const v2u*)p; return (f32x4){bflo(w.x), bfhi(w.x), bflo(w.y), bfhi(w.y)}; }
+#define SQ4(v) (((v)[0] * (v)[0] + (v)[1] * (v)[1]) + ((v)[2] * (v)[2] + (v)[3] * (v)[3]))
 __device__ __forceinline__ void phase_p1(const Args& a, const Ctx& C) {
     const float* MOD = (const float*)(a.ws + WS_MOD); bf16* H = (bf16*)(a.ws + WS_H); const float* npm = a.in[8];
-    for (int m = C.vcu * NWAVES + C.wave; m < MT; m += C.G * NWAVES) {
-        const float* xr = xrow_ptr(a, m); const float* md = MOD + (size_t)seq_of(m) * NMOD;
-        f32x4 v[4]; float ss = 0.f;
-#pragma unroll
-        for (int j = 0; j < 4; ++j) { v[j] = *(const f32x4*)(xr + 4 * C.lane + 256 * j); ss += (v[j][0] * v[j][0] + v[j][1] * v[j][1]) + (v[j][2] * v[j][2] + v[j][3] * v[j][3]); }
+    const int NGW = C.G * NWAVES; int m = C.vcu * NWAVES + C.wave;
+    f32x4 nv[4];
+    if (m < MT) { const float* xr = xrow_ptr(a, m);
+#pragma unroll
+        for (int j = 0; j < 4; ++j) nv[j] = *(const f32x4*)(xr + 4 * C.lane + 256 * j); }
+    for (; m < MT; m += NGW) {
+        f32x4 v[4];
+#pragma unroll
+        for (int j = 0; j < 4; ++j) v[j] = nv[j];
+        if (m + NGW < MT) { const float* xr = xrow_ptr(a, m + NGW);
+#pragma unroll
+            for (int j = 0; j < 4; ++j) nv[j] = *(const f32x4*)(xr + 4 * C.lane + 256 * j); }
+        const float* md = MOD + (size_t)seq_of(m) * NMOD;
+        float ss = 0.f;
+#pragma unroll
+        for (int j = 0; j < 4; ++j) ss += SQ4(v[j]);
         const float rs = rsqrtf(wave_sum(ss) * (1.f / DM) + EPS);
 #pragma unroll
         for (int j = 0; j < 4; ++j) { const int c = 4 * C.lane + 256 * j;
@@ -382,22 +422,40 @@
             store4bf(H + (size_t)m * DM + c, v[j] * rs * g * (sc + 1.f) + sh); }
     }
 }
+__device__ __forceinline__ void load_mrow(const Args& a, const bf16* MB, int m, int lane, int nparts, f32x4 (&mv)[4]) {
+#pragma unroll
+    for (int j = 0; j < 4; ++j) { const int c = 4 * lane + 256 * j;
+        if (m < MP) mv[j] = load4bf(MB + (size_t)m * DM + c);
+        else { const float* pp = (const float*)(a.ws + WS_PART) + (size_t)(m - MP) * DM + c; mv[j] = *(const f32x4*)pp;
+            for (int q = 1; q < nparts; ++q) mv[j] += *(const f32x4*)(pp + (size_t)q * MS * DM); } }
+}
 __device__ __forceinline__ void phase_p5(const Args& a, const Ctx& C) {
     const float* MOD = (const float*)(a.ws + WS_MOD); bf16* H = (bf16*)(a.ws + WS_H); const bf16* MB = (const bf16*)(a.ws + WS_MB);
     const float* npost = a.in[9]; const float* npre = a.in[17];
-    for (int m = C.vcu * NWAVES + C.wave; m < MT; m += C.G * NWAVES) {
-        const float* xr = xrow_ptr(a, m); const float* md = MOD + (size_t)seq_of(m) * NMOD;
-        f32x4 mv[4]; float ss = 0.f;
-#pragma unroll
-        for (int j = 0; j < 4; ++j) { mv[j] = load4bf(MB + (size_t)m * DM + 4 * C.lane + 256 * j); ss += (mv[j][0] * mv[j][0] + mv[j][1] * mv[j][1]) + (mv[j][2] * mv[j][2] + mv[j][3] * mv[j][3]); }
+    const int NGW = C.G * NWAVES; int m = C.vcu * NWAVES + C.wave;
+    f32x4 nm[4], nx[4];
+    if (m < MT) { load_mrow(a, MB, m, C.lane, 4, nm); const float* xr = xrow_ptr(a, m);
+#pragma unroll
+        for (int j = 0; j < 4; ++j) nx[j] = *(const f32x4*)(xr + 4 * C.lane + 256 * j); }
+    for (; m < MT; m += NGW) {
+        f32x4 mv[4], x1[4];
+#pragma unroll
+        for (int j = 0; j < 4; ++j) { mv[j] = nm[j]; x1[j] = nx[j]; }
+        if (m + NGW < MT) { load_mrow(a, MB, m + NGW, C.lane, 4, nm); const float* xr = xrow_ptr(a, m + NGW);
+#pragma unroll
+            for (int j = 0; j < 4; ++j) nx[j] = *(const f32x4*)(xr + 4 * C.lane + 256 * j); }
+        const float* md = MOD + (size_t)seq_of(m) * NMOD;
+        float ss = 0.f;
+#pragma unroll
+        for (int j = 0; j < 4; ++j) ss += SQ4(mv[j]);
         const float rs = rsqrtf(wave_sum(ss) * (1.f / DM) + EPS);
-        f32x4 x1[4]; float ss2 = 0.f;
+        float ss2 = 0.f;
 #pragma unroll
         for (int j = 0; j < 4; ++j) { const int c = 4 * C.lane + 256 * j;
-            const f32x4 xv = *(const f32x4*)(xr + c), g = *(const f32x4*)(npost + c), g1 = *(const f32x4*)(md + 2 * DM + c);
-            x1[j] = xv + g1 * (mv[j] * rs * g);
+            const f32x4 g = *(const f32x4*)(npost + c), g1 = *(const f32x4*)(md + 2 * DM + c);
+            x1[j] = x1[j] + g1 * (mv[j] * rs * g);
             *(f32x4*)(a.out + O_Y + (size_t)m * DM + c) = x1[j];
-            ss2 += (x1[j][0] * x1[j][0] + x1[j][1] * x1[j][1]) + (x1[j][2] * x1[j][2] + x1[j][3] * x1[j][3]); }
+            ss2 += SQ4(x1[j]); }
         const float rs2 = rsqrtf(wave_sum(ss2) * (1.f / DM) + EPS);
 #pragma unroll
         for (int j = 0; j < 4; ++j) { const int c = 4 * C.lane + 256 * j;
@@ -407,16 +465,27 @@
 }
 __device__ __forceinline__ void phase_p8(const Args& a, const Ctx& C) {
     const float* MOD = (const float*)(a.ws + WS_MOD); const bf16* FB = (const bf16*)(a.ws + WS_FB); const float* npf = a.in[18];
-    for (int m = C.vcu * NWAVES + C.wave; m < MT; m += C.G * NWAVES) {
+    const int NGW = C.G * NWAVES; int m = C.vcu * NWAVES + C.wave;
+    f32x4 nf[4], nx[4];
+    if (m < MT) { load_mrow(a, FB, m, C.lane, 11, nf);
+#pragma unroll
+        for (int j = 0; j < 4; ++j) nx[j] = *(const f32x4*)(a.out + O_Y + (size_t)m * DM + 4 * C.lane + 256 * j); }
+    for (; m < MT; m += NGW) {
+        f32x4 fv[4], x1[4];
+#pragma unroll
+        for (int j = 0; j < 4; ++j) { fv[j] = nf[j]; x1[j] = nx[j]; }
+        if (m + NGW < MT) { load_mrow(a, FB, m + NGW, C.lane, 11, nf);
+#pragma unroll
+            for (int j = 0; j < 4; ++j) nx[j] = *(const f32x4*)(a.out + O_Y + (size_t)(m + NGW) * DM + 4 * C.lane + 256 * j); }
         const float* md = MOD + (size_t)seq_of(m) * NMOD;
-        f32x4 fv[4]; float ss = 0.f;
-#pragma unroll
-        for (int j = 0; j < 4; ++j) { fv[j] = load4bf(FB + (size_t)m * DM + 4 * C.lane + 256 * j); ss += (fv[j][0] * fv[j][0] + fv[j][1] * fv[j][1]) + (fv[j][2] * fv[j][2] + fv[j][3] * fv[j][3]); }
+        float ss = 0.f;
+#pragma unroll
+        for (int j = 0; j < 4; ++j) ss += SQ4(fv[j]);
         const float rs = rsqrtf(wave_sum(ss) * (1.f / DM) + EPS);
 #pragma unroll
-        for (int j = 0; j < 4; ++j) { const int c = 4 * C.lane + 256 * j; float* op = a.out + O_Y + (size_t)m * DM + c;
-            const f32x4 x1 = *(const f32x4*)op, g = *(const f32x4*)(npf + c), g2 = *(const f32x4*)(md + 5 * DM + c);
-            *(f32x4*)op = x1 + g2 * (fv[j] * rs * g); }
+        for (int j = 0; j < 4; ++j) { const int c = 4 * C.lane + 256 * j;
+            const f32x4 g = *(const f32x4*)(npf + c), g2 = *(const f32x4*)(md + 5 * DM + c);
+            *(f32x4*)(a.out + O_Y + (size_t)m * DM + c) = x1[j] + g2 * (fv[j] * rs * g); }
     }
 }
 constexpr int A_LF = 0, A_LFS = 132, A_PT = 33792, A_QD = 35840, A_KD = 53248, A_KET = 70656, A_VT = 89088, A_PP = 107520, A_LB = 116736;
@@ -640,41 +709,48 @@
         for (int c = 0; c < 4; ++c) so[(size_t)(k4 + c) * 128] = S[c];
     }
 }
-__device__ __forceinline__ void hgrn_pass_c(const Args& a, const Ctx& C, int item) {
+__device__ __forceinline__ void hgrn_pass_c(const Args& a, const Ctx& C, int item, int par) {
     const bf16* Z = (const bf16*)(a.ws + WS_Z); bf16* H = (bf16*)(a.ws + WS_H); const float* DS = (const float*)(a.ws + WS_DS);
     const bf16* QDG = (const bf16*)((unsigned char*)a.out + OUT_QD); const float* OI = (const float*)((unsigned char*)a.out + OUT_OI); const float* gnw = a.in[11];
     const int bh = item >> 5, n = item & 31, b = bh >> 2, h = bh & 3, tok0 = b * SEQ + n * 64;
-    const int w = C.wave, tb = w & 3, vh = w >> 2, i = C.lane & 15, kq = C.lane >> 4;
-    f32x4 acc[4];
-#pragma unroll
-    for (int vb = 0; vb < 4; ++vb) acc[vb] = (f32x4){0.f, 0.f, 0.f, 0.f};
-    const int t = 16 * tb + i;
-    const bf16* qp = QDG + (size_t)(tok0 + t) * 512 + h * 128 + kq * 8;
-    const float* sp = DS + (size_t)item * 16384 + (size_t)(64 * vh + i) * 128 + kq * 8;
-    f32x4 oi[4], gwv[4]; v2u zgv[4];
-#pragma unroll
-    for (int vb = 0; vb < 4; ++vb) { const int v0 = 64 * vh + 16 * vb + kq * 4; oi[vb] = *(const f32x4*)(OI + (size_t)(tok0 + t) * 512 + h * 128 + v0);
-        gwv[vb] = *(const f32x4*)(gnw + v0); zgv[vb] = *(const v2u*)(Z + (size_t)(tok0 + t) * NIN + ZG + h * 128 + v0); }
-#pragma unroll
-    for (int ks = 0; ks < 4; ++ks) { const bf16x8 B = *(const bf16x8*)(qp + ks * 32);
-#pragma unroll
-        for (int vb = 0; vb < 4; ++vb) { const float* p = sp + vb * 16 * 128 + ks * 32; const bf16x8 A = pack8(*(const f32x4*)p, *(const f32x4*)(p + 4)); acc[vb] = MFMA16(A, B, acc[vb]); } }
-    float ss = 0.f; f32x4 o[4];
-#pragma unroll
-    for (int vb = 0; vb < 4; ++vb) { o[vb] = acc[vb] + oi[vb];
-        ss += (o[vb][0] * o[vb][0] + o[vb][1] * o[vb][1]) + (o[vb][2] * o[vb][2] + o[vb][3] * o[vb][3]); }
-    ss += __shfl_xor(ss, 16); ss += __shfl_xor(ss, 32);
-    LAS float* SS = (LAS float*)C.lds;
-    if (C.lane < 16) SS[w * 16 + C.lane] = ss;
-    __syncthreads();
-    const float rs = rsqrtf((SS[w * 16 + i] + SS[(w ^ 4) * 16 + i]) * (1.f / 128.f) + EPS);
-#pragma unroll
-    for (int vb = 0; vb < 4; ++vb) { const int v0 = 64 * vh + 16 * vb + kq * 4; const f32x4 gw = gwv[vb], zg = (f32x4){bflo(zgv[vb].x), bfhi(zgv[vb].x), bflo(zgv[vb].y), bfhi(zgv[vb].y)};
-        store4bf(H + (size_t)(tok0 + t) * DM + h * 128 + v0, (f32x4){o[vb][0] * rs * gw[0] * silu2_f(zg[0]), o[vb][1] * rs * gw[1] * silu2_f(zg[1]), o[vb][2] * rs * gw[2] * silu2_f(zg[2]), o[vb][3] * rs * gw[3] * silu2_f(zg[3])}); }
-    __syncthreads();
+    const int w = C.wave, i = C.lane & 15, kq = C.lane >> 4, v0 = 16 * w + kq * 4;
+    const float* sp = DS + (size_t)item * 16384 + (size_t)(16 * w + i) * 128 + kq * 8;
+    f32x4 sa[4][2];
+#pragma unroll
+    for (int ks = 0; ks < 4; ++ks) { sa[ks][0] = *(const f32x4*)(sp + ks * 32); sa[ks][1] = *(const f32x4*)(sp + ks * 32 + 4); }
+    bf16x8 Bq[4][4]; f32x4 oi[4]; v2u zgv[4];
+#pragma unroll
+    for (int tb = 0; tb < 4; ++tb) { const size_t tok = (size_t)(tok0 + 16 * tb + i);
+#pragma unroll
+        for (int ks = 0; ks < 4; ++ks) Bq[tb][ks] = *(const bf16x8*)(QDG + tok * 512 + h * 128 + ks * 32 + kq * 8);
+        oi[tb] = *(const f32x4*)(OI + tok * 512 + h * 128 + v0); zgv[tb] = *(const v2u*)(Z + tok * NIN + ZG + h * 128 + v0); }
+    const f32x4 gw = *(const f32x4*)(gnw + v0);
+    bf16x8 Af[4];
+#pragma unroll
+    for (int ks = 0; ks < 4; ++ks) Af[ks] = pack8(sa[ks][0], sa[ks][1]);
+    f32x4 o[4]; float ss[4];
+#pragma unroll
+    for (int tb = 0; tb < 4; ++tb) { f32x4 acc = oi[tb];
+#pragma unroll
+        for (int ks = 0; ks < 4; ++ks) acc = MFMA16(Af[ks], Bq[tb][ks], acc);
+        o[tb] = acc; float q = SQ4(acc); q += __shfl_xor(q, 16); q += __shfl_xor(q, 32); ss[tb] = q; }
+    LAS float* SS = (LAS float*)C.lds + par * 512;
+    if (kq == 0) {
+#pragma unroll
+        for (int tb = 0; tb < 4; ++tb) SS[w * 64 + 16 * tb + i] = ss[tb]; }
+    __syncthreads();
+#pragma unroll
+    for (int tb = 0; tb < 4; ++tb) { float tot = 0.f;
+#pragma unroll
+        for (int ww = 0; ww < 8; ++ww) tot += SS[ww * 64 + 16 * tb + i];
+        const float rs = rsqrtf(tot * (1.f / 128.f) + EPS);
+        const f32x4 zg = (f32x4){bflo(zgv[tb].x), bfhi(zgv[tb].x), bflo(zgv[tb].y), bfhi(zgv[tb].y)};
+        store4bf(H + (size_t)(tok0 + 16 * tb + i) * DM + h * 128 + v0, (f32x4){o[tb][0] * rs * gw[0] * silu2_f(zg[0]), o[tb][1] * rs * gw[1] * silu2_f(zg[1]), o[tb][2] * rs * gw[2] * silu2_f(zg[2]), o[tb][3] * rs * gw[3] * silu2_f(zg[3])}); }
 }
 __device__ __forceinline__ void phase_m3(const Args& a, const Ctx& C) {
-    for (int it = C.vcu; it < NBP * 4 * 32; it += C.G) hgrn_pass_c(a, C, it);
+    int par = 0;
+    for (int it = C.vcu; it < NBP * 4 * 32; it += C.G) { hgrn_pass_c(a, C, it, par); par ^= 1; }
+    __syncthreads();
 }
 
 __global__ void __launch_bounds__(NTHR, 2) mk_fwd(Args args) {
@@ -698,22 +774,22 @@
     if (IN(0)) { phase_p0(args, C); SEAM(0); }
     if (IN(1)) { phase_mod(args, C); SEAM(1); }
     if (IN(2)) { phase_p1(args, C); SEAM(2); }
-    if (IN(3)) { pg8::Gemm g{H, (const bf16*)(args.ws + WS_WIN), MT, NIN, DM}; pg8::StaticOrder S; S.init(MT, NIN, C.G, (int)blockIdx.x);
-        pg8::EpiStore E{Zb, NIN};
+    if (IN(3)) { pg8::Gemm g{H, (const bf16*)(args.ws + WS_WIN), MT, NIN, DM}; pg8::StaticOrder S; S.init(MT, NIN, DM, C.G, (int)blockIdx.x);
+        pg8::EpiStore E{Zb, NIN, nullptr, 0, 0};
         pg8::gemm_phase<pg8::EpiStore, pg8::StaticOrder, true, true>(C.lds, g, S, E); SEAM(3); }
     if (IN(4)) { phase_m1(args, C); SEAM(4); }
     if (IN(5)) { phase_m2(args, C); SEAM(5); }
     if (IN(6)) { phase_m3(args, C); SEAM(6); }
-    if (IN(7)) { pg8::Gemm g{H, (const bf16*)(args.ws + WS_WOUT), MT, DM, DM}; pg8::StaticOrder S; S.init(MT, DM, C.G, (int)blockIdx.x);
-        pg8::EpiStore E{(bf16*)(args.ws + WS_MB), DM};
-        pg8::gemm_phase<pg8::EpiStore, pg8::StaticOrder, true, true>(C.lds, g, S, E); SEAM(7); }
+    if (IN(7)) { pg8::Gemm g{H, (const bf16*)(args.ws + WS_WOUT), MT, DM, DM}; pg8::SplitOrder S; S.init(MP, MS, DM, DM, 4, C.G, (int)blockIdx.x);
+        pg8::EpiStore E{(bf16*)(args.ws + WS_MB), DM, (float*)(args.ws + WS_PART), MP, MS};
+        pg8::gemm_phase<pg8::EpiStore, pg8::SplitOrder, true, true>(C.lds, g, S, E); SEAM(7); }
     if (IN(8)) { phase_p5(args, C); SEAM(8); }
-    if (IN(9)) { pg8::Gemm g{H, (const bf16*)(args.ws + WS_WGU), MT, NGU, DM}; pg8::StaticOrder S; S.init(MT, NGU, C.G, (int)blockIdx.x);
+    if (IN(9)) { pg8::Gemm g{H, (const bf16*)(args.ws + WS_WGU), MT, NGU, DM}; pg8::StaticOrder S; S.init(MT, NGU, DM, C.G, (int)blockIdx.x);
         pg8::EpiSwiGLU E{(bf16*)(args.ws + WS_ACT), DFF};
         pg8::gemm_phase<pg8::EpiSwiGLU, pg8::StaticOrder, true, true>(C.lds, g, S, E); SEAM(9); }
-    if (IN(10)) { pg8::Gemm g{(const bf16*)(args.ws + WS_ACT), (const bf16*)(args.ws + WS_WDN), MT, DM, DFF}; pg8::StaticOrder S; S.init(MT, DM, C.G, (int)blockIdx.x);
-        pg8::EpiStore E{(bf16*)(args.ws + WS_FB), DM};
-        pg8::gemm_phase<pg8::EpiStore, pg8::StaticOrder, true, true>(C.lds, g, S, E); SEAM(10); }
+    if (IN(10)) { pg8::Gemm g{(const bf16*)(args.ws + WS_ACT), (const bf16*)(args.ws + WS_WDN), MT, DM, DFF}; pg8::SplitOrder S; S.init(MP, MS, DM, DFF, 4, C.G, (int)blockIdx.x);
+        pg8::EpiStore E{(bf16*)(args.ws + WS_FB), DM, (float*)(args.ws + WS_PART), MP, MS};
+        pg8::gemm_phase<pg8::EpiStore, pg8::SplitOrder, true, true>(C.lds, g, S, E); SEAM(10); }
     if (IN(11)) { phase_p8(args, C); }
 #undef IN
 #undef SEAM
@@ -722,7 +798,7 @@
 extern "C" void kernel_launch(void* const* d_in, const int* in_sizes, int n_in, void* d_out, int out_size, void* d_ws, size_t ws_size, hipStream_t stream) {
     static int grid = 0;
     if (grid == 0) {
-        if (n_in != 22 || ws_size < WS_END) { fprintf(stderr, "kernel_launch: unexpected inputs (n_in %d, ws %zu)\n", n_in, ws_size); grid = -1; return; }
+        if (n_in != 22 || ws_size < 256 * MiB) { fprintf(stderr, "kernel_launch: unexpected inputs (n_in %d, ws %zu)\n", n_in, ws_size); grid = -1; return; }
         int dev = 0, cus = 0, per_cu = 0;
         if (hipGetDevice(&dev) != hipSuccess || hipDeviceGetAttribute(&cus, hipDeviceAttributeMultiprocessorCount, dev) != hipSuccess) { grid = -1; return; }
         if (hipFuncSetAttribute((const void*)mk_fwd, hipFuncAttributeMaxDynamicSharedMemorySize, LDS_BYTES) != hipSuccess) { fprintf(stderr, "kernel_launch: hipFuncSetAttribute failed\n"); grid = -1; return; }
```

Result: faster. 831.6 us (-2.0%).
